# Kernel optimization log

Hardware: AMD Instinct MI355X
Metric: run time of the kernel (lower is better)

## Reference

```python
"""Two-layer hybrid DiT-style backbone over latent tokens with an un-noised context prefix.

Layer i uses token mixer (i mod 2): 0 = differential attention (Diff-Transformer) with
QK-norm and 2-D axial rotary on latent tokens, 1 = grouped FNet Fourier mixing.
Every layer is wrapped by a macaron pair of half-step SwiGLU FFNs, and every sub-layer
is pre-RMSNorm + adaLN (shift, scale, gate from SiLU(cond) through a per-layer linear map).
Latent tokens are conditioned on c, context tokens on the learned constant c_ctx; both
streams share all layer weights.

Inputs:  x (BATCH, SEQ, D_MODEL), c (BATCH, D_MODEL), ctx (BATCH, CTX_LEN, D_MODEL),
         c_ctx (D_MODEL,), plus per-layer parameters.
Output:  latent stream (BATCH, SEQ, D_MODEL).
"""
import math
import jax, jax.numpy as jnp
from jax import lax

D_MODEL = 1024
BATCH = 16
SEQ = 2048
DEPTH = 2

CTX_LEN = 256
GRID_W = 64
N_MIXERS = 2
N_HEADS = 8
HEAD_DIM = 64
V_DIM = 2 * HEAD_DIM
QK_WIDTH = N_HEADS * 2 * HEAD_DIM
V_WIDTH = N_HEADS * V_DIM
ROPE_THETA = 10000.0
ROPE_PAIRS = HEAD_DIM // 4
N_FOURIER_GROUPS = 4
FOURIER_GROUP = D_MODEL // N_FOURIER_GROUPS
D_FF = 2816
N_MOD = 9
Q_BLOCK = 128
EPS = 1e-6
N_ATTN_LAYERS = (DEPTH + N_MIXERS - 1) // N_MIXERS
N_FOURIER_LAYERS = DEPTH // N_MIXERS


def rms_norm(x, g):
    x32 = x.astype(jnp.float32)
    y = x32 * lax.rsqrt(jnp.mean(x32 * x32, axis=-1, keepdims=True) + EPS)
    return (y * g.astype(jnp.float32)).astype(x.dtype)


def modulate(h, shift, scale):
    return h * (1 + scale) + shift


def swiglu(h, w_gu, w_d):
    g, u = jnp.split(h @ w_gu, 2, axis=-1)
    return (jax.nn.silu(g) * u) @ w_d


def ada_params(cond, w_mod, b_mod):
    m = jax.nn.silu(cond) @ w_mod + b_mod
    m = m.reshape(m.shape[:-1] + (N_MOD, 1, D_MODEL))
    return [m[..., k, :, :] for k in range(N_MOD)]


def axial_rope_tables(n_tokens):
    rows = n_tokens // GRID_W
    row = jnp.repeat(jnp.arange(rows, dtype=jnp.float32), GRID_W)
    col = jnp.tile(jnp.arange(GRID_W, dtype=jnp.float32), rows)
    inv_freq = ROPE_THETA ** (-(jnp.arange(ROPE_PAIRS, dtype=jnp.float32) / ROPE_PAIRS))
    ang = jnp.concatenate([row[:, None] * inv_freq, col[:, None] * inv_freq], axis=-1)
    ang = ang.reshape(n_tokens, 2, ROPE_PAIRS)
    return jnp.cos(ang), jnp.sin(ang)


def apply_axial_rope(t, cos, sin):
    shp = t.shape
    t = t.reshape(shp[:-1] + (2, 2, ROPE_PAIRS))
    t1, t2 = t[..., 0, :], t[..., 1, :]
    cs = cos.astype(t.dtype)[:, None, None]
    sn = sin.astype(t.dtype)[:, None, None]
    out = jnp.stack([t1 * cs - t2 * sn, t2 * cs + t1 * sn], axis=-2)
    return out.reshape(shp)


def diff_attn_core(q, k, v, lam):
    s = jnp.einsum('bqhcd,bkhcd->bhcqk', q.astype(jnp.float32), k.astype(jnp.float32))
    p = jax.nn.softmax(s * (1.0 / math.sqrt(HEAD_DIM)), axis=-1)
    a = p[:, :, 0] - lam * p[:, :, 1]
    return jnp.einsum('bhqk,bkhe->bqhe', a.astype(v.dtype), v)


def split_qkv(h, w_qkv):
    b, n, _ = h.shape
    qkv = h @ w_qkv
    q = qkv[..., :QK_WIDTH].reshape(b, n, N_HEADS, 2, HEAD_DIM)
    k = qkv[..., QK_WIDTH:2 * QK_WIDTH].reshape(b, n, N_HEADS, 2, HEAD_DIM)
    v = qkv[..., 2 * QK_WIDTH:].reshape(b, n, N_HEADS, V_DIM)
    return q, k, v


def diff_head_out(o, sub_g, w_o, lambda_init):
    b, n = o.shape[:2]
    o = rms_norm(o, sub_g) * (1.0 - lambda_init)
    return o.reshape(b, n, V_WIDTH) @ w_o


def diff_attention(hx, hy, w_qkv, w_o, q_g, k_g, lq1, lk1, lq2, lk2, sub_g,
                   lambda_init, cos, sin, with_ctx_queries):
    b, n, _ = hx.shape
    lam = (jnp.exp(jnp.sum(lq1.astype(jnp.float32) * lk1.astype(jnp.float32)))
           - jnp.exp(jnp.sum(lq2.astype(jnp.float32) * lk2.astype(jnp.float32)))
           + lambda_init)
    q, k, v = split_qkv(hx, w_qkv)
    q = apply_axial_rope(rms_norm(q, q_g), cos, sin)
    k = apply_axial_rope(rms_norm(k, k_g), cos, sin)
    qy, ky, vy = split_qkv(hy, w_qkv)
    ky = rms_norm(ky, k_g)
    keys = jnp.concatenate([ky, k], axis=1)
    vals = jnp.concatenate([vy, v], axis=1)
    nb = n // Q_BLOCK
    qb = q.reshape(b, nb, Q_BLOCK, N_HEADS, 2, HEAD_DIM).swapaxes(0, 1)
    ob = lax.map(lambda qq: diff_attn_core(qq, keys, vals, lam), qb)
    o = ob.swapaxes(0, 1).reshape(b, n, N_HEADS, V_DIM)
    out_x = diff_head_out(o, sub_g, w_o, lambda_init)
    out_y = None
    if with_ctx_queries:
        qy = rms_norm(qy, q_g)
        oy = diff_attn_core(qy, ky, vy, lam)
        out_y = diff_head_out(oy, sub_g, w_o, lambda_init)
    return out_x, out_y


def fourier_mix(h, w_f):
    b, n, d = h.shape
    hg = h.astype(jnp.float32).reshape(b, n, N_FOURIER_GROUPS, FOURIER_GROUP)
    f = jnp.fft.fft2(hg, axes=(1, 3), norm="ortho").real
    return f.reshape(b, n, d).astype(h.dtype) @ w_f


def setup_inputs(seed: int = 0) -> dict:
    key = jax.random.key(seed)
    ks = jax.random.split(key, 24)
    nrm = jax.random.normal
    f32 = jnp.float32
    NA, NF = N_ATTN_LAYERS, N_FOURIER_LAYERS
    return {
        "x": nrm(ks[0], (BATCH, SEQ, D_MODEL), f32),
        "c": nrm(ks[1], (BATCH, D_MODEL), f32),
        "ctx": nrm(ks[2], (BATCH, CTX_LEN, D_MODEL), f32),
        "c_ctx": nrm(ks[3], (D_MODEL,), f32),
        "norm_g": 1.0 + 0.05 * nrm(ks[4], (DEPTH, 3, D_MODEL), f32),
        "w_mod": 0.5 * nrm(ks[5], (DEPTH, D_MODEL, N_MOD * D_MODEL), f32) * D_MODEL ** -0.5,
        "b_mod": 0.01 * nrm(ks[6], (DEPTH, N_MOD * D_MODEL), f32),
        "ffn1_w_gu": nrm(ks[7], (DEPTH, D_MODEL, 2 * D_FF), f32) * D_MODEL ** -0.5,
        "ffn1_w_d": nrm(ks[8], (DEPTH, D_FF, D_MODEL), f32) * D_FF ** -0.5,
        "ffn2_w_gu": nrm(ks[9], (DEPTH, D_MODEL, 2 * D_FF), f32) * D_MODEL ** -0.5,
        "ffn2_w_d": nrm(ks[10], (DEPTH, D_FF, D_MODEL), f32) * D_FF ** -0.5,
        "attn_w_qkv": nrm(ks[11], (NA, D_MODEL, 2 * QK_WIDTH + V_WIDTH), f32) * D_MODEL ** -0.5,
        "attn_w_o": nrm(ks[12], (NA, V_WIDTH, D_MODEL), f32) * V_WIDTH ** -0.5,
        "attn_q_g": 1.0 + 0.05 * nrm(ks[13], (NA, HEAD_DIM), f32),
        "attn_k_g": 1.0 + 0.05 * nrm(ks[14], (NA, HEAD_DIM), f32),
        "attn_lam_q1": 0.1 * nrm(ks[15], (NA, HEAD_DIM), f32),
        "attn_lam_k1": 0.1 * nrm(ks[16], (NA, HEAD_DIM), f32),
        "attn_lam_q2": 0.1 * nrm(ks[17], (NA, HEAD_DIM), f32),
        "attn_lam_k2": 0.1 * nrm(ks[18], (NA, HEAD_DIM), f32),
        "attn_sub_g": 1.0 + 0.05 * nrm(ks[19], (NA, V_DIM), f32),
        "fourier_w": nrm(ks[20], (NF, D_MODEL, D_MODEL), f32) * D_MODEL ** -0.5,
    }


def reference(x, c, ctx, c_ctx, norm_g, w_mod, b_mod, ffn1_w_gu, ffn1_w_d, ffn2_w_gu,
              ffn2_w_d, attn_w_qkv, attn_w_o, attn_q_g, attn_k_g, attn_lam_q1, attn_lam_k1,
              attn_lam_q2, attn_lam_k2, attn_sub_g, fourier_w):
    n_lat = x.shape[1]
    cos, sin = axial_rope_tables(n_lat)
    y = ctx
    for i in range(DEPTH):
        kind = i % N_MIXERS
        ctx_needed_after = any(j % N_MIXERS == 0 for j in range(i + 1, DEPTH))
        ctx_in_layer = ctx_needed_after or kind == 0
        mx = ada_params(c, w_mod[i], b_mod[i])
        x = x + 0.5 * mx[2] * swiglu(modulate(rms_norm(x, norm_g[i, 0]), mx[0], mx[1]),
                                     ffn1_w_gu[i], ffn1_w_d[i])
        if ctx_in_layer:
            my = ada_params(c_ctx, w_mod[i], b_mod[i])
            y = y + 0.5 * my[2] * swiglu(modulate(rms_norm(y, norm_g[i, 0]), my[0], my[1]),
                                         ffn1_w_gu[i], ffn1_w_d[i])
        hx = modulate(rms_norm(x, norm_g[i, 1]), mx[3], mx[4])
        if kind == 0:
            a = i // N_MIXERS
            hy = modulate(rms_norm(y, norm_g[i, 1]), my[3], my[4])
            lambda_init = 0.8 - 0.6 * math.exp(-0.3 * i)
            ox, oy = diff_attention(hx, hy, attn_w_qkv[a], attn_w_o[a], attn_q_g[a],
                                    attn_k_g[a], attn_lam_q1[a], attn_lam_k1[a],
                                    attn_lam_q2[a], attn_lam_k2[a], attn_sub_g[a],
                                    lambda_init, cos, sin, ctx_needed_after)
            x = x + mx[5] * ox
            if ctx_needed_after:
                y = y + my[5] * oy
        else:
            f = i // N_MIXERS
            x = x + mx[5] * fourier_mix(hx, fourier_w[f])
            if ctx_needed_after:
                hy = modulate(rms_norm(y, norm_g[i, 1]), my[3], my[4])
                y = y + my[5] * fourier_mix(hy, fourier_w[f])
        x = x + 0.5 * mx[8] * swiglu(modulate(rms_norm(x, norm_g[i, 2]), mx[6], mx[7]),
                                     ffn2_w_gu[i], ffn2_w_d[i])
        if ctx_needed_after:
            y = y + 0.5 * my[8] * swiglu(modulate(rms_norm(y, norm_g[i, 2]), my[6], my[7]),
                                         ffn2_w_gu[i], ffn2_w_d[i])
    return x
```

## Files before the change

### kernel.hip

```cpp
#include <hip/hip_runtime.h>
#include <hip/hip_cooperative_groups.h>
#include <cstdio>
#include <cstdint>
namespace cg = cooperative_groups;

#define LAS __attribute__((address_space(3)))
typedef unsigned short bf16;
typedef short bf16x8 __attribute__((ext_vector_type(8)));
typedef float f32x4 __attribute__((ext_vector_type(4)));
typedef float f32x2 __attribute__((ext_vector_type(2)));
typedef float f32x16 __attribute__((ext_vector_type(16)));
typedef unsigned u32x4 __attribute__((ext_vector_type(4)));
typedef unsigned u32x2 __attribute__((ext_vector_type(2)));
typedef __bf16 bf16x2_t __attribute__((ext_vector_type(2)));

__device__ __forceinline__ unsigned pk2(float lo, float hi) { f32x2 v = {lo, hi}; bf16x2_t b = __builtin_convertvector(v, bf16x2_t); return __builtin_bit_cast(unsigned, b); }
__device__ __forceinline__ float bf_lo(unsigned w) { return __uint_as_float(w << 16); }
__device__ __forceinline__ float bf_hi(unsigned w) { return __uint_as_float(w & 0xffff0000u); }
__device__ __forceinline__ float wave_sum(float v) {
#pragma unroll
    for (int o = 1; o < 64; o <<= 1) v += __shfl_xor(v, o);
    return v;
}

namespace pg8 {
#define PG8_LAS __attribute__((address_space(3)))
typedef unsigned short bf16_t;
constexpr int BM = 256, BK = 64, HALF = 128, HTB = HALF * BK * 2, STAGE_BYTES = 8 * HTB, NXCD = 8, WGM = 8;

__host__ __device__ __forceinline__ int lds_byte(int r, int c) { const int st = (r >> 4) * 2 + (c >> 5), rr = r & 15, cc = c & 31, ob = rr * 64 + cc * 2; return st * 1024 + (ob ^ (((ob >> 9) & 1) << 5)); }
__host__ __device__ __forceinline__ void stage_rc(int b, int& R, int& C) { const int st = b / 1024, sb = b % 1024, swz = sb ^ (((sb >> 9) & 1) << 5); R = (st >> 1) * 16 + swz / 64; C = (st & 1) * 32 + (swz % 64) / 2; }
__host__ __device__ __forceinline__ int perm32(int rho) { const int n = rho >> 4, i = rho & 15; return 8 * (i >> 2) + 4 * n + (i & 3); }

struct Unit { int pm, pn, g; };
struct Gemm { const bf16_t* A; const bf16_t* Bt; int K, lda, ldb; unsigned gstepA, gstepB; };

struct Order {
    int nM, nN, per, total, G, c, remapM, remapN;
    __device__ __forceinline__ void init(int nM_, int nN_, int nG_, int remapM_, int remapN_, int G_, int c_) { nM = nM_; nN = nN_; per = nM_ * nN_; total = per * nG_; remapM = remapM_; remapN = remapN_; G = G_; c = c_; }
    __device__ __forceinline__ bool next(int i, Unit& u) const {
        const long L = (long)i * G + c; if (L >= total) return false;
        int wgid = (int)L; { const int q = total / NXCD, r = total % NXCD, xcd = wgid % NXCD, off = wgid / NXCD; wgid = (xcd < r ? xcd * (q + 1) : r * (q + 1) + (xcd - r) * q) + off; }
        u.g = wgid / per; const int w = wgid % per;
        const int nig = WGM * nN, gid = w / nig, fm = gid * WGM, gsz = (nM - fm) < WGM ? (nM - fm) : WGM;
        int pm = fm + ((w % nig) % gsz), pn = (w % nig) / gsz;
        if (remapM) pm = (pm >> 3) * 9 + 1 + (pm & 7);
        if (remapN) pn = (pn >> 3) * 9 + 1 + (pn & 7);
        u.pm = pm; u.pn = pn; return true;
    }
    __device__ __forceinline__ void a_ready(const Unit&) const {}
    __device__ __forceinline__ void done(const Unit&) const {}
};

struct EpiBf16Split {
    static constexpr bool PERM = true, AFTER_DRAIN = false;
    bf16_t* O; int ldc; int split_cols; size_t split_stride;
    __device__ __forceinline__ void operator()(const f32x4 (&acc)[2][2][4][2], const Unit& u, int wr, int wc, int fr, int fq) const {
        const int row0 = u.pm * BM + wr * 64 + fr; int colt = u.pn * BM; bf16_t* base = O;
        { const int t = colt / split_cols; base += (size_t)t * split_stride; colt -= t * split_cols; }
        const int col0 = colt + wc * 32 + 8 * fq;
#pragma unroll
        for (int ai = 0; ai < 2; ++ai)
#pragma unroll
            for (int m = 0; m < 4; ++m) { bf16_t* rowp = base + (size_t)(row0 + ai * HALF + m * 16) * ldc + col0;
#pragma unroll
                for (int bj = 0; bj < 2; ++bj) { const f32x4 v0 = acc[ai][bj][m][0], v1 = acc[ai][bj][m][1];
                    u32x4 w; w.x = pk2(v0[0], v0[1]); w.y = pk2(v0[2], v0[3]); w.z = pk2(v1[0], v1[1]); w.w = pk2(v1[2], v1[3]);
                    *(u32x4*)(rowp + bj * HALF) = w; } }
    }
};
struct EpiSwiglu {
    static constexpr bool PERM = true, AFTER_DRAIN = false;
    bf16_t* O;
    __device__ __forceinline__ void operator()(const f32x4 (&acc)[2][2][4][2], const Unit& u, int wr, int wc, int fr, int fq) const {
        const int row0 = u.pm * BM + wr * 64 + fr, col0 = u.pn * HALF + wc * 32 + 8 * fq;
#pragma unroll
        for (int ai = 0; ai < 2; ++ai)
#pragma unroll
            for (int m = 0; m < 4; ++m) { bf16_t* rowp = O + (size_t)(row0 + ai * HALF + m * 16) * 2816 + col0;
                float v[8];
#pragma unroll
                for (int n = 0; n < 2; ++n)
#pragma unroll
                    for (int j = 0; j < 4; ++j) { const float g = acc[ai][0][m][n][j], uu = acc[ai][1][m][n][j];
                        v[4 * n + j] = g * uu * __builtin_amdgcn_rcpf(1.0f + __builtin_amdgcn_exp2f(-1.44269504089f * g)); }
                u32x4 w; w.x = pk2(v[0], v[1]); w.y = pk2(v[2], v[3]); w.z = pk2(v[4], v[5]); w.w = pk2(v[6], v[7]);
                *(u32x4*)rowp = w; }
    }
};
struct EpiGateRes {
    static constexpr bool PERM = false, AFTER_DRAIN = false;
    const float* resx; const float* resy; float* outx; float* outy; const float* ada; int kg; float coef;
    __device__ __forceinline__ void operator()(const f32x4 (&acc)[2][2][4][2], const Unit& u, int wr, int wc, int fr, int fq) const {
        const int b = u.pm / 9, j = u.pm % 9; const float* rb; float* ob; int s;
        if (j == 0) { const size_t off = (size_t)b * 256 * 1024; rb = resy + off; ob = outy + off; s = 16; }
        else { const size_t off = ((size_t)b * 2048 + (size_t)(j - 1) * 256) * 1024; rb = resx + off; ob = outx + off; s = b; }
        const float* gate = ada + (size_t)(s * 9 + kg) * 1024;
        const int row0 = wr * 64 + fr, col0 = u.pn * BM + wc * 32 + 4 * fq;
        f32x4 gv[2][2];
#pragma unroll
        for (int bj = 0; bj < 2; ++bj)
#pragma unroll
            for (int n = 0; n < 2; ++n) gv[bj][n] = *(const f32x4*)(gate + col0 + bj * HALF + n * 16) * coef;
#pragma unroll
        for (int ai = 0; ai < 2; ++ai)
#pragma unroll
            for (int m = 0; m < 4; ++m) { const size_t roff = (size_t)(row0 + ai * HALF + m * 16) * 1024 + col0;
#pragma unroll
                for (int bj = 0; bj < 2; ++bj)
#pragma unroll
                    for (int n = 0; n < 2; ++n) { const f32x4 r = *(const f32x4*)(rb + roff + bj * HALF + n * 16);
                        *(f32x4*)(ob + roff + bj * HALF + n * 16) = r + gv[bj][n] * acc[ai][bj][m][n]; } }
    }
};
struct EpiChan {
    static constexpr bool PERM = true, AFTER_DRAIN = false;
    bf16_t* XT;
    __device__ __forceinline__ void operator()(const f32x4 (&acc)[2][2][4][2], const Unit& u, int wr, int wc, int fr, int fq) const {
        const int b = u.pn / 9, jt = u.pn % 9 - 1;
        bf16_t* base = XT + (size_t)(b * 1024 + u.g * 256) * 4096 + u.pm * 2048 + jt * 256;
        const int row0 = wr * 64 + fr, col0 = wc * 32 + 8 * fq;
#pragma unroll
        for (int ai = 0; ai < 2; ++ai)
#pragma unroll
            for (int m = 0; m < 4; ++m) { bf16_t* rowp = base + (size_t)(row0 + ai * HALF + m * 16) * 4096 + col0;
#pragma unroll
                for (int bj = 0; bj < 2; ++bj) { const f32x4 v0 = acc[ai][bj][m][0], v1 = acc[ai][bj][m][1];
                    u32x4 w; w.x = pk2(v0[0], v0[1]); w.y = pk2(v0[2], v0[3]); w.z = pk2(v1[0], v1[1]); w.w = pk2(v1[2], v1[3]);
                    *(u32x4*)(rowp + bj * HALF) = w; } }
    }
};

template <class Epi, class Sched, bool ALIGN_EPI = true>
__device__ __forceinline__ void gemm_phase(PG8_LAS unsigned char* lds, const Gemm g, const Sched& S, const Epi& E) {
    int tid = threadIdx.x; asm volatile("" : "+v"(tid));
    const int wid = __builtin_amdgcn_readfirstlane(tid >> 6), lane = tid & 63, wr = wid >> 2, wc = wid & 3, fr = lane & 15, fq = lane >> 4;
    int K = g.K; asm volatile("" : "+s"(K));
    const int nt = K / BK;
    unsigned voffA[2], voffB[2];
#pragma unroll
    for (int i = 0; i < 2; ++i) { int R, C; stage_rc(tid * 16 + i * 8192, R, C); const int Rb = Epi::PERM ? ((R & ~31) + perm32(R & 31)) : R;
        voffA[i] = (unsigned)(R * g.lda + C) * 2u; voffB[i] = (unsigned)(Rb * g.ldb + C) * 2u; }
    const size_t kstep = (size_t)(BK * 2);
    const size_t hstepA = (size_t)HALF * g.lda * 2, hstepB = (size_t)HALF * g.ldb * 2;
    const size_t tstepA = 2 * hstepA, tstepB = 2 * hstepB;
    const unsigned ldsw = (unsigned)wid * 1024u;
    const int aoff = lds_byte(wr * 64 + fr, fq * 8), boff = lds_byte(wc * 32 + fr, fq * 8);
#define PG8_SA(b, h) (((b) * 2 + (h)) * HTB)
#define PG8_SB(b, h) ((4 + (b) * 2 + (h)) * HTB)
#define PG8_STAGE(bufoff, gbase, voff) do { _Pragma("unroll") for (int _i = 0; _i < 2; ++_i) \
        __builtin_amdgcn_global_load_lds((const unsigned*)((const char*)(gbase) + (voff)[_i]), (PG8_LAS unsigned*)(lds + (bufoff) + ldsw + _i * 8192), 16, 0, 0); } while (0)
#define PG8_LDA(dst, b, h) do { _Pragma("unroll") for (int m = 0; m < 4; ++m) _Pragma("unroll") for (int k = 0; k < 2; ++k) dst[m][k] = *(const PG8_LAS bf16x8*)(lds + PG8_SA(b, h) + aoff + m * 2048 + k * 1024); } while (0)
#define PG8_LDB(dst, b, h) do { _Pragma("unroll") for (int n = 0; n < 2; ++n) _Pragma("unroll") for (int k = 0; k < 2; ++k) dst[n][k] = *(const PG8_LAS bf16x8*)(lds + PG8_SB(b, h) + boff + n * 2048 + k * 1024); } while (0)
#define PG8_MMA(ai, bj, At, Bt) do { __builtin_amdgcn_s_setprio(1); _Pragma("unroll") for (int m = 0; m < 4; ++m) _Pragma("unroll") for (int n = 0; n < 2; ++n) _Pragma("unroll") for (int k = 0; k < 2; ++k) \
        acc[ai][bj][m][n] = __builtin_amdgcn_mfma_f32_16x16x32_bf16(Bt[n][k], At[m][k], acc[ai][bj][m][n], 0, 0, 0); __builtin_amdgcn_s_setprio(0); } while (0)
#define PG8_WAIT_V(n) asm volatile("s_waitcnt vmcnt(" #n ")" ::: "memory")
#define PG8_WAIT_L(n) asm volatile("s_waitcnt lgkmcnt(" #n ")" ::: "memory")
#define PG8_BAR __builtin_amdgcn_s_barrier()
#define PG8_SCHED __builtin_amdgcn_sched_barrier(0)
    Unit cur, nxt; int ui = 0;
    if (!S.next(0, cur)) return;
    f32x4 acc[2][2][4][2];
#pragma unroll
    for (int a = 0; a < 2; ++a)
#pragma unroll
        for (int b = 0; b < 2; ++b)
#pragma unroll
            for (int m = 0; m < 4; ++m)
#pragma unroll
                for (int n = 0; n < 2; ++n) acc[a][b][m][n] = (f32x4){0.f, 0.f, 0.f, 0.f};
    bf16x8 At[4][2], B0[2][2], B1[2][2];
    const char* cA = (const char*)g.A + (size_t)cur.pm * tstepA + (size_t)cur.g * g.gstepA; const char* cB = (const char*)g.Bt + (size_t)cur.pn * tstepB + (size_t)cur.g * g.gstepB;
    S.a_ready(cur);
    PG8_STAGE(PG8_SB(0, 0), cB, voffB); PG8_STAGE(PG8_SB(0, 1), cB + hstepB, voffB); PG8_STAGE(PG8_SA(0, 0), cA, voffA); PG8_STAGE(PG8_SA(0, 1), cA + hstepA, voffA);
    if (wr == 1) PG8_BAR;
    PG8_WAIT_V(2); PG8_BAR;
    PG8_STAGE(PG8_SB(1, 0), cB + kstep, voffB); PG8_STAGE(PG8_SA(1, 0), cA + kstep, voffA); PG8_STAGE(PG8_SB(1, 1), cB + hstepB + kstep, voffB);
    PG8_WAIT_V(6); PG8_BAR;
    for (;;) {
        const bool has_next = S.next(ui + 1, nxt);
        const char* nA = has_next ? (const char*)g.A + (size_t)nxt.pm * tstepA + (size_t)nxt.g * g.gstepA : cA; const char* nB = has_next ? (const char*)g.Bt + (size_t)nxt.pn * tstepB + (size_t)nxt.g * g.gstepB : cB;
        for (int t = 0; t < nt; t += 2) {
            const bool last = (t == nt - 2);
            const char* a1 = cA + (size_t)(t + 1) * kstep;
            const char* a2 = last ? nA : cA + (size_t)(t + 2) * kstep; const char* b2 = last ? nB : cB + (size_t)(t + 2) * kstep;
            const char* a3 = a2 + kstep; const char* b3 = b2 + kstep;
            if (last && has_next) S.a_ready(nxt);
            PG8_LDB(B0, 0, 0); PG8_LDB(B1, 0, 1); PG8_SCHED; PG8_LDA(At, 0, 0); PG8_STAGE(PG8_SA(1, 1), a1 + hstepA, voffA);
            PG8_WAIT_V(8); PG8_WAIT_L(0); PG8_BAR; PG8_MMA(0, 0, At, B0); PG8_MMA(0, 1, At, B1); PG8_BAR; PG8_SCHED;
            PG8_LDA(At, 0, 1); PG8_STAGE(PG8_SB(0, 0), b2, voffB); PG8_STAGE(PG8_SB(0, 1), b2 + hstepB, voffB); PG8_STAGE(PG8_SA(0, 0), a2, voffA);
            PG8_WAIT_V(8); PG8_WAIT_L(0); PG8_BAR; PG8_MMA(1, 0, At, B0); PG8_MMA(1, 1, At, B1); PG8_BAR; PG8_SCHED;
            PG8_LDB(B0, 1, 0); PG8_LDB(B1, 1, 1); PG8_SCHED; PG8_LDA(At, 1, 0); PG8_STAGE(PG8_SA(0, 1), a2 + hstepA, voffA);
            PG8_WAIT_V(8); PG8_WAIT_L(0); PG8_BAR; PG8_MMA(0, 0, At, B0); PG8_MMA(0, 1, At, B1); PG8_BAR; PG8_SCHED;
            PG8_LDA(At, 1, 1); PG8_STAGE(PG8_SB(1, 0), b3, voffB); PG8_STAGE(PG8_SB(1, 1), b3 + hstepB, voffB); PG8_STAGE(PG8_SA(1, 0), a3, voffA);
            PG8_WAIT_V(8); PG8_WAIT_L(0); PG8_BAR; PG8_MMA(1, 0, At, B0); PG8_MMA(1, 1, At, B1); PG8_BAR; PG8_SCHED;
        }
        if constexpr (ALIGN_EPI) { if (wr == 0) PG8_BAR; }
        E(acc, cur, wr, wc, fr, fq); S.done(cur);
        if (!has_next) break;
#pragma unroll
        for (int a = 0; a < 2; ++a)
#pragma unroll
            for (int b = 0; b < 2; ++b)
#pragma unroll
                for (int m = 0; m < 4; ++m)
#pragma unroll
                    for (int n = 0; n < 2; ++n) acc[a][b][m][n] = (f32x4){0.f, 0.f, 0.f, 0.f};
        cur = nxt; cA = nA; cB = nB; ++ui;
        if constexpr (ALIGN_EPI) { if (wr == 1) PG8_BAR; }
    }
    PG8_WAIT_V(0);
    if constexpr (!ALIGN_EPI) { if (wr == 0) PG8_BAR; }
    PG8_BAR;
#undef PG8_SA
#undef PG8_SB
#undef PG8_STAGE
#undef PG8_LDA
#undef PG8_LDB
#undef PG8_MMA
#undef PG8_WAIT_V
#undef PG8_WAIT_L
#undef PG8_BAR
#undef PG8_SCHED
}
}


#define XB_TMO      128
#define XB_XCNT(j)  (256  + 64 * (j))
#define XB_XSUB(j)  (1280 + 64 * (j))
#define XB_XGEN(j)  (2304 + 64 * (j))
#define XB_TOP      3328
#define XB_TOPGEN   3392
#define XCD_BAR_WORDS 3456
#define XB_SPIN_CAP (1u << 18)
__device__ __forceinline__ unsigned xb_ld(unsigned* p)              { return __hip_atomic_load(p, __ATOMIC_RELAXED, __HIP_MEMORY_SCOPE_AGENT); }
__device__ __forceinline__ unsigned xb_add(unsigned* p, unsigned v) { return __hip_atomic_fetch_add(p, v, __ATOMIC_RELAXED, __HIP_MEMORY_SCOPE_AGENT); }
__device__ __forceinline__ unsigned xb_xcc_id() { return (unsigned)__builtin_amdgcn_s_getreg((3 << 11) | 20) & 0xFu; }
#define XB_SPIN(cond, bar) do { unsigned _sp = 0; while (cond) { __builtin_amdgcn_s_sleep(1); \
    if ((++_sp & 255u) == 0u) { if (xb_ld(&(bar)[XB_TMO])) break; if (_sp > XB_SPIN_CAP) { atomicAdd(&(bar)[XB_TMO], 1u); break; } } } } while (0)
struct XcdBarrier { unsigned* bar; unsigned x; volatile LAS unsigned* st; };
__device__ __forceinline__ XcdBarrier xcd_barrier_post(unsigned* bar, volatile LAS unsigned* st) {
    XcdBarrier b; b.bar = bar; b.x = xb_xcc_id(); b.st = st;
    if (threadIdx.x == 0) (void)xb_add(&bar[XB_XCNT(b.x)], 1u);
    return b;
}
__device__ __forceinline__ void xcd_barrier_complete(unsigned* bar, unsigned x, unsigned& nloc, unsigned& nx) {
    const unsigned G = gridDim.x * gridDim.y * gridDim.z;
    unsigned sum, cnt, mine, sp = 0u;
    for (;;) {
        sum = 0u; cnt = 0u; mine = 0u;
#pragma unroll
        for (unsigned j = 0; j < 16; ++j) { const unsigned c = xb_ld(&bar[XB_XCNT(j)]); sum += c; cnt += (c > 0u) ? 1u : 0u; mine = (j == x) ? c : mine; }
        if (sum == G) break;
        __builtin_amdgcn_s_sleep(1);
        if ((++sp & 255u) == 0u) { if (xb_ld(&bar[XB_TMO])) break; if (sp > XB_SPIN_CAP) { atomicAdd(&bar[XB_TMO], 1u); break; } }
    }
    nloc = mine > 0u ? mine : 1u; nx = cnt > 0u ? cnt : 1u;
}
__device__ __forceinline__ void xcd_barrier(const XcdBarrier& b) {
    asm volatile("s_waitcnt vmcnt(0)" ::: "memory");
    __syncthreads();
    if (threadIdx.x == 0) {
        unsigned* bar = b.bar;
        __builtin_amdgcn_s_waitcnt(0);
        unsigned nloc = b.st[0], nx = b.st[1];
        if (nloc == 0u) { xcd_barrier_complete(bar, b.x, nloc, nx); b.st[0] = nloc; b.st[1] = nx; }
        const unsigned old = xb_add(&bar[XB_XSUB(b.x)], 1u);
        const unsigned gen = old / nloc;
        if (old + 1u == (gen + 1u) * nloc) {
            __builtin_amdgcn_fence(__ATOMIC_RELEASE, "agent");
            asm volatile("s_waitcnt vmcnt(0)" ::: "memory");
            const unsigned og = xb_add(&bar[XB_TOP], 1u);
            const unsigned tg = og / nx;
            if (og + 1u == (tg + 1u) * nx) xb_add(&bar[XB_TOPGEN], 1u);
            else XB_SPIN(xb_ld(&bar[XB_TOPGEN]) == tg, bar);
            __builtin_amdgcn_fence(__ATOMIC_ACQUIRE, "agent");
            xb_add(&bar[XB_XGEN(b.x)], 1u);
            asm volatile("s_waitcnt vmcnt(0)" ::: "memory");
        } else {
            XB_SPIN(xb_ld(&bar[XB_XGEN(b.x)]) == gen, bar);
            __builtin_amdgcn_fence(__ATOMIC_ACQUIRE, "agent");
            asm volatile("s_waitcnt vmcnt(0)" ::: "memory");
        }
    }
    __syncthreads();
}

constexpr int DM = 1024, NB = 16, SEQ = 2048, CTX = 256, TOK = 2304, MC = NB * TOK  , MX = NB * SEQ  , DFF = 2816, NGU = 5632, NMOD = 9216;
constexpr float EPS = 1e-6f;
constexpr float QSCALE = 0.125f * 1.44269504089f;
constexpr size_t MiB = 1u << 20;
constexpr size_t WS_ADA = 1 * MiB;
constexpr size_t WS_SCAL = 3 * MiB;
constexpr size_t WS_ROPE = 3 * MiB + 4096;
constexpr size_t WS_WGU = 4 * MiB;
constexpr size_t WS_WD = 48 * MiB;
constexpr size_t WS_WQKV = 70 * MiB;
constexpr size_t WS_WO = 76 * MiB;
constexpr size_t WS_WF = 78 * MiB;
constexpr size_t WS_DFTS = 80 * MiB;
constexpr size_t WS_DFTC = 96 * MiB;
constexpr size_t WS_Y1 = 98 * MiB;
constexpr size_t WS_HB = 114 * MiB;
constexpr size_t WS_BIG = 186 * MiB;
constexpr size_t WS_END = 402 * MiB;
constexpr size_t WGU_SZ = (size_t)NGU * DM * 2, WD_SZ = (size_t)DM * DFF * 2;
constexpr size_t QK_STRIDE = (size_t)MC * DM;
constexpr int LDS_BYTES = 147456;

__device__ __forceinline__ void transpose_item(const float* W, int K, int N, bf16* WT, bool gu, LAS float* scr, int item, int lane) {
    const int nblk = N / 64, kb = item / nblk, nb = item % nblk, k0 = 64 * kb, n0 = 64 * nb;
    int r0 = n0;
    if (gu) { const int jj = (n0 < DFF) ? n0 : n0 - DFF; r0 = (jj >> 7) * 256 + (jj & 127) + ((n0 < DFF) ? 0 : 128); }
    const int n4 = lane & 15, kr = lane >> 4;
    const float* wp = W + (size_t)(k0 + kr) * N + n0 + 4 * n4;
    f32x4 v[16];
#pragma unroll
    for (int i = 0; i < 16; ++i) v[i] = *(const f32x4*)(wp + (size_t)(4 * i) * N);
#pragma unroll
    for (int i = 0; i < 16; ++i) { LAS float* d = scr + (4 * i + kr) * 65 + 4 * n4; d[0] = v[i].x; d[1] = v[i].y; d[2] = v[i].z; d[3] = v[i].w; }
    asm volatile("s_waitcnt lgkmcnt(0)" ::: "memory");
    const int c = lane & 7;
#pragma unroll
    for (int j = 0; j < 8; ++j) { const int n = (lane >> 3) + 8 * j; const LAS float* q = scr + (8 * c) * 65 + n;
        u32x4 o; o.x = pk2(q[0 * 65], q[1 * 65]); o.y = pk2(q[2 * 65], q[3 * 65]); o.z = pk2(q[4 * 65], q[5 * 65]); o.w = pk2(q[6 * 65], q[7 * 65]);
        *(u32x4*)(WT + (size_t)(r0 + n) * K + k0 + 8 * c) = o; }
    asm volatile("s_waitcnt lgkmcnt(0)" ::: "memory");
}

struct Args { const float* in[21]; float* out; unsigned char* ws; int ph_lo, ph_hi; };

__device__ __forceinline__ void norm_phase(const float* xsrc, const float* ysrc, const float* gvec, const float* ada, int kshift, bf16* hb, bool with_ctx, int vcu, int NGW) {
    int tid = threadIdx.x; asm volatile("" : "+v"(tid));
    const int lane = tid & 63, gw = vcu * 8 + __builtin_amdgcn_readfirstlane(tid >> 6);
    const int nrows = with_ctx ? MC : MX;
    for (int i = gw; i < nrows; i += NGW) {
        int b, j;
        if (with_ctx) { b = i / TOK; j = i % TOK; } else { b = i >> 11; j = 256 + (i & 2047); }
        const float* src; int s;
        if (j < CTX) { src = ysrc + ((size_t)b * CTX + j) * DM; s = 16; } else { src = xsrc + ((size_t)b * SEQ + (j - CTX)) * DM; s = b; }
        const f32x4* xr = (const f32x4*)src + lane;
        f32x4 v[4]; float ss = 0.f;
#pragma unroll
        for (int q = 0; q < 4; ++q) { v[q] = xr[64 * q]; ss += (v[q].x * v[q].x + v[q].y * v[q].y) + (v[q].z * v[q].z + v[q].w * v[q].w); }
        const float rstd = rsqrtf(wave_sum(ss) * (1.f / DM) + EPS);
        const f32x4* gp = (const f32x4*)gvec + lane; const f32x4* shp = (const f32x4*)(ada + (size_t)(s * 9 + kshift) * DM) + lane; const f32x4* scp = shp + DM / 4;
        u32x2* o8 = (u32x2*)(hb + ((size_t)b * TOK + j) * DM) + lane;
#pragma unroll
        for (int q = 0; q < 4; ++q) { const f32x4 gg = gp[64 * q], sh = shp[64 * q], sc = scp[64 * q];
            const f32x4 o = v[q] * rstd * gg * (sc + 1.0f) + sh;
            u32x2 w; w.x = pk2(o.x, o.y); w.y = pk2(o.z, o.w); o8[64 * q] = w; }
    }
}

__device__ __forceinline__ void ada_phase(LAS unsigned char* lds, const float* c, const float* c_ctx, const float* w_mod, const float* b_mod, float* ada, int G, int bid) {
    int tid = threadIdx.x; asm volatile("" : "+v"(tid));
    LAS float* sc = (LAS float*)lds;
    LAS float* red = (LAS float*)(lds + 17 * 1024 * 4);
    for (int i = tid; i < 17 * 1024; i += 512) { const int s = i >> 10, k = i & 1023; const float v = (s < 16) ? c[s * 1024 + k] : c_ctx[k]; sc[i] = v / (1.0f + __expf(-v)); }
    __syncthreads();
    const int lane = tid & 63, w = tid >> 6, n4 = lane & 15, kr = lane >> 4;
    for (int item = bid; item < 288; item += G) {
        const int layer = item / 144, c0 = (item % 144) * 64;
        const float* W = w_mod + (size_t)layer * 1024 * NMOD + (size_t)(w * 128 + kr) * NMOD + c0 + 4 * n4;
        const LAS float* scp = sc + w * 128 + kr;
        f32x4 acc[17];
#pragma unroll
        for (int s = 0; s < 17; ++s) acc[s] = (f32x4){0.f, 0.f, 0.f, 0.f};
#pragma unroll 4
        for (int st = 0; st < 32; ++st) { const f32x4 wv = *(const f32x4*)(W + (size_t)(4 * st) * NMOD);
#pragma unroll
            for (int s = 0; s < 17; ++s) acc[s] += wv * scp[s * 1024 + 4 * st]; }
#pragma unroll
        for (int s = 0; s < 17; ++s)
#pragma unroll
            for (int e = 0; e < 4; ++e) { float v = acc[s][e]; v += __shfl_xor(v, 16); v += __shfl_xor(v, 32); if (lane < 16) red[(w * 17 + s) * 64 + 4 * n4 + e] = v; }
        __syncthreads();
        for (int o = tid; o < 17 * 64; o += 512) { const int s = o >> 6, cc = o & 63; float sum = 0.f;
#pragma unroll
            for (int q = 0; q < 8; ++q) sum += red[(q * 17 + s) * 64 + cc];
            ada[(size_t)(layer * 17 + s) * NMOD + c0 + cc] = sum + b_mod[layer * NMOD + c0 + cc]; }
        __syncthreads();
    }
}

__device__ __forceinline__ void qknorm_phase(bf16* Qr, bf16* Kr, const float* qg, const float* kg, const f32x2* rope, int vcu, int NGW) {
    int tid = threadIdx.x; asm volatile("" : "+v"(tid));
    const int lane = tid & 63, gw = vcu * 8 + __builtin_amdgcn_readfirstlane(tid >> 6);
    for (int it = gw; it < MC * 2; it += NGW) {
        const int r = it >> 1, which = it & 1, b = r / TOK, j = r % TOK;
        if (j < CTX && which == 0) continue;
        bf16* p = (which ? Kr : Qr) + (size_t)r * DM + lane * 16;
        const u32x4 w0 = *(const u32x4*)p, w1 = *(const u32x4*)(p + 8);
        float v[16];
        v[0] = bf_lo(w0.x); v[1] = bf_hi(w0.x); v[2] = bf_lo(w0.y); v[3] = bf_hi(w0.y); v[4] = bf_lo(w0.z); v[5] = bf_hi(w0.z); v[6] = bf_lo(w0.w); v[7] = bf_hi(w0.w);
        v[8] = bf_lo(w1.x); v[9] = bf_hi(w1.x); v[10] = bf_lo(w1.y); v[11] = bf_hi(w1.y); v[12] = bf_lo(w1.z); v[13] = bf_hi(w1.z); v[14] = bf_lo(w1.w); v[15] = bf_hi(w1.w);
        float ss = 0.f;
#pragma unroll
        for (int i = 0; i < 16; ++i) ss += v[i] * v[i];
        ss += __shfl_xor(ss, 1); ss += __shfl_xor(ss, 2);
        const float rstd = rsqrtf(ss * (1.f / 64.f) + EPS);
        const float* gn = (which ? kg : qg) + (lane & 3) * 16;
#pragma unroll
        for (int i = 0; i < 16; ++i) v[i] = v[i] * rstd * gn[i];
        if (j >= CTX) {
            const int pos = j - CTX, axis = (lane >> 1) & 1, half = lane & 1;
            const f32x2* cs = rope + ((size_t)pos * 2 + axis) * 16;
#pragma unroll
            for (int i = 0; i < 16; ++i) { const float pv = __shfl_xor(v[i], 1); const f32x2 t = cs[i];
                v[i] = half ? (v[i] * t.x + pv * t.y) : (v[i] * t.x - pv * t.y); }
        }
        if (which == 0) {
#pragma unroll
            for (int i = 0; i < 16; ++i) v[i] *= QSCALE;
        }
        u32x4 o0, o1;
        o0.x = pk2(v[0], v[1]); o0.y = pk2(v[2], v[3]); o0.z = pk2(v[4], v[5]); o0.w = pk2(v[6], v[7]);
        o1.x = pk2(v[8], v[9]); o1.y = pk2(v[10], v[11]); o1.z = pk2(v[12], v[13]); o1.w = pk2(v[14], v[15]);
        *(u32x4*)p = o0; *(u32x4*)(p + 8) = o1;
    }
}

constexpr int AT_ROW = 144, AT_BUF = 256 * AT_ROW  , AT_X = 0, AT_OUT = 2 * AT_BUF  , AT_OROW = 272;
__device__ __forceinline__ int crow(int i, int h) { return (i & 3) + 8 * (i >> 2) + 4 * h; }
__device__ __forceinline__ void attn_phase(LAS unsigned char* lds, const bf16* Q, const bf16* Kt, const bf16* VT, bf16* O, const float* sub_g, float lam, float cref, float out_scale, int G, int bid) {
    int tid = threadIdx.x; asm volatile("" : "+v"(tid));
    const int lane = tid & 63, r = lane & 31, h = lane >> 5, wid = __builtin_amdgcn_readfirstlane(tid >> 6), c = wid & 1, qg = wid >> 1;
    const int vcu = (G % 8 == 0) ? (bid % 8) * (G / 8) + bid / 8 : bid;
    const int srow = tid >> 3, spart = tid & 7;
    const int rsw = (r & 19) | ((r & 4) << 1) | ((r & 8) >> 1);
    const int koff = (c * 64 + rsw) * AT_ROW + h * 16, voff = (128 + r) * AT_ROW + h * 16;
    for (int unit = vcu; unit < NB * 8 * 16; unit += G) {
        const int bh = unit >> 4, qb = unit & 15, b = bh >> 3, hh = bh & 7, q0 = qb * 128;
        const bf16* qp = Q + ((size_t)b * TOK + CTX + q0 + qg * 32 + r) * DM + hh * 128 + c * 64 + h * 8;
        bf16x8 qf[4];
#pragma unroll
        for (int d0 = 0; d0 < 4; ++d0) qf[d0] = *(const bf16x8*)(qp + d0 * 16);
        const bf16* kg0 = Kt + ((size_t)b * TOK + srow) * DM + hh * 128 + spart * 8;
        const bf16* vg0 = VT + ((size_t)(b * 1024 + hh * 128 + srow)) * TOK + spart * 8;
        f32x16 o[4];
#pragma unroll
        for (int d = 0; d < 4; ++d)
#pragma unroll
            for (int i = 0; i < 16; ++i) o[d][i] = 0.f;
        float lsum = 0.f;
        u32x4 st[4];
        st[0] = *(const u32x4*)(kg0); st[1] = *(const u32x4*)(kg0 + 64); st[2] = *(const u32x4*)(vg0); st[3] = *(const u32x4*)(vg0 + (size_t)64 * TOK);
#pragma unroll
        for (int i = 0; i < 4; ++i) *(LAS u32x4*)(lds + (srow + 64 * i) * AT_ROW + spart * 16) = st[i];
        __syncthreads();
        for (int t = 0; t < TOK / 64; ++t) {
            const int buf = (t & 1) * AT_BUF;
            if (t + 1 < TOK / 64) { const bf16* kg = kg0 + (size_t)(t + 1) * 64 * DM; const bf16* vg = vg0 + (t + 1) * 64;
                st[0] = *(const u32x4*)(kg); st[1] = *(const u32x4*)(kg + 64); st[2] = *(const u32x4*)(vg); st[3] = *(const u32x4*)(vg + (size_t)64 * TOK); }
            bf16x8 pf[2][2];
#pragma unroll
            for (int blk = 0; blk < 2; ++blk) {
                f32x16 s;
#pragma unroll
                for (int i = 0; i < 16; ++i) s[i] = -cref;
#pragma unroll
                for (int d0 = 0; d0 < 4; ++d0) { const bf16x8 kf = *(const LAS bf16x8*)(lds + buf + koff + blk * 32 * AT_ROW + d0 * 32);
                    s = __builtin_amdgcn_mfma_f32_32x32x16_bf16(kf, qf[d0], s, 0, 0, 0); }
#pragma unroll
                for (int i = 0; i < 16; ++i) { s[i] = __builtin_amdgcn_exp2f(s[i]); lsum += s[i]; }
#pragma unroll
                for (int sx = 0; sx < 2; ++sx) { u32x4 w; w.x = pk2(s[8 * sx], s[8 * sx + 1]); w.y = pk2(s[8 * sx + 2], s[8 * sx + 3]); w.z = pk2(s[8 * sx + 4], s[8 * sx + 5]); w.w = pk2(s[8 * sx + 6], s[8 * sx + 7]);
                    pf[blk][sx] = __builtin_bit_cast(bf16x8, w); }
            }
#pragma unroll
            for (int dvb = 0; dvb < 4; ++dvb)
#pragma unroll
                for (int blk = 0; blk < 2; ++blk)
#pragma unroll
                    for (int sx = 0; sx < 2; ++sx) { const bf16x8 vf = *(const LAS bf16x8*)(lds + buf + voff + dvb * 32 * AT_ROW + blk * 64 + sx * 32);
                        o[dvb] = __builtin_amdgcn_mfma_f32_32x32x16_bf16(vf, pf[blk][sx], o[dvb], 0, 0, 0); }
            if (t + 1 < TOK / 64) {
#pragma unroll
                for (int i = 0; i < 4; ++i) *(LAS u32x4*)(lds + (AT_BUF - buf) + (srow + 64 * i) * AT_ROW + spart * 16) = st[i];
            }
            __syncthreads();
        }
        const float l = lsum + __shfl_xor(lsum, 32);
        LAS float* X = (LAS float*)(lds + AT_X);
        if (c == 1) { const float f = lam / l;
#pragma unroll
            for (int dvb = 0; dvb < 4; ++dvb)
#pragma unroll
                for (int i = 0; i < 16; ++i) X[(qg * 128 + dvb * 32 + crow(i, h)) * 32 + r] = o[dvb][i] * f; }
        __syncthreads();
        if (c == 0) { const float f = 1.0f / l; float ss = 0.f;
#pragma unroll
            for (int dvb = 0; dvb < 4; ++dvb)
#pragma unroll
                for (int i = 0; i < 16; ++i) { const float v = o[dvb][i] * f - X[(qg * 128 + dvb * 32 + crow(i, h)) * 32 + r]; o[dvb][i] = v; ss += v * v; }
            ss += __shfl_xor(ss, 32);
            const float rstd = rsqrtf(ss * (1.f / 128.f) + EPS) * out_scale;
#pragma unroll
            for (int dvb = 0; dvb < 4; ++dvb)
#pragma unroll
                for (int i4 = 0; i4 < 4; ++i4) { const int dv = dvb * 32 + 8 * i4 + 4 * h; const f32x4 sg = *(const f32x4*)(sub_g + dv);
                    u32x2 w; w.x = pk2(o[dvb][4 * i4] * rstd * sg.x, o[dvb][4 * i4 + 1] * rstd * sg.y); w.y = pk2(o[dvb][4 * i4 + 2] * rstd * sg.z, o[dvb][4 * i4 + 3] * rstd * sg.w);
                    *(LAS u32x2*)(lds + AT_OUT + (qg * 32 + r) * AT_OROW + dv * 2) = w; } }
        __syncthreads();
#pragma unroll
        for (int i = 0; i < 4; ++i) { const int ch = tid + 512 * i, row = ch >> 4, part = ch & 15;
            const u32x4 v = *(const LAS u32x4*)(lds + AT_OUT + row * AT_OROW + part * 16);
            *(u32x4*)(O + ((size_t)b * TOK + CTX + q0 + row) * DM + hh * 128 + part * 8) = v; }
    }
    __syncthreads();
}

__global__ void __launch_bounds__(512, 2) fwd_kernel(Args args) {
    extern __shared__ __attribute__((aligned(16))) unsigned char lds_raw[];
    LAS unsigned char* lds = (LAS unsigned char*)lds_raw;
    cg::grid_group grid = cg::this_grid();
    const int tid = threadIdx.x, lane = tid & 63, wave = __builtin_amdgcn_readfirstlane(tid >> 6);
    const int G = gridDim.x, bid = blockIdx.x;
    const int vcu = (G % 8 == 0) ? (bid % 8) * (G / 8) + bid / 8 : bid;
    const int gw = vcu * 8 + wave, NGW = G * 8;
    unsigned char* ws = args.ws;
    const float* x_in = args.in[0]; const float* c_in = args.in[1]; const float* ctx_in = args.in[2]; const float* c_ctx = args.in[3];
    const float* norm_g = args.in[4]; const float* w_mod = args.in[5]; const float* b_mod = args.in[6];

    const float* w_qkv = args.in[11]; const float* w_o = args.in[12]; const float* q_g = args.in[13]; const float* k_g = args.in[14];
    const float* lq1 = args.in[15]; const float* lk1 = args.in[16]; const float* lq2 = args.in[17]; const float* lk2 = args.in[18];
    const float* sub_g = args.in[19]; const float* w_f = args.in[20];
    float* out = args.out;
    float* ada = (float*)(ws + WS_ADA); float* scal = (float*)(ws + WS_SCAL); f32x2* rope = (f32x2*)(ws + WS_ROPE);
    bf16* WQKV = (bf16*)(ws + WS_WQKV); bf16* WO = (bf16*)(ws + WS_WO); bf16* WF = (bf16*)(ws + WS_WF);
    bf16* DFTS = (bf16*)(ws + WS_DFTS); bf16* DFTC = (bf16*)(ws + WS_DFTC);
    float* Y1 = (float*)(ws + WS_Y1); bf16* HB = (bf16*)(ws + WS_HB); bf16* BIG = (bf16*)(ws + WS_BIG);
    const int lo = args.ph_lo, hi = args.ph_hi;
    int ph = 0;
    unsigned* barw = (unsigned*)ws;
    volatile LAS unsigned* bst = (volatile LAS unsigned*)(lds + LDS_BYTES - 64);
    if (tid < 2) bst[tid] = 0u;
    if (bid == 0) { for (int i = tid; i < XCD_BAR_WORDS; i += 512) __hip_atomic_store(barw + i, 0u, __ATOMIC_RELAXED, __HIP_MEMORY_SCOPE_AGENT); }
    __syncthreads();
    XcdBarrier xbar; xbar.bar = barw; xbar.x = 0; xbar.st = bst;
#ifndef REP_MASK
#define REP_MASK 0
#endif
#define NREP(k) (((REP_MASK >> (k)) & 1) ? 2 : 1)
#define RUN() (lo <= ph && ph < hi)
#define SEAM() do { if (lo <= ph && ph + 1 < hi) { if (ph == 0) { grid.sync(); xbar = xcd_barrier_post(barw, bst); } else { xcd_barrier(xbar); if ((REP_MASK >> 6) & 1) { xcd_barrier(xbar); } } } ++ph; } while (0)

    if (RUN()) for (int rep = 0; rep < NREP(0); ++rep) {
        if (rep) grid.sync();
        for (int r2 = 0; r2 < NREP(8); ++r2) ada_phase(lds, c_in, c_ctx, w_mod, b_mod, ada, G, bid);
        LAS float* scr = (LAS float*)(lds + wave * 16640);
        constexpr int I_GU = 16 * 88, I_D = 44 * 16, I_QKV = 16 * 48, I_O = 16 * 16;
        constexpr int NITEMS = 4 * I_GU + 4 * I_D + I_QKV + 2 * I_O;
        for (int r2 = 0; r2 < NREP(9); ++r2)
        for (int it = gw; it < NITEMS; it += NGW) {
            int q = it;
            if (q < 4 * I_GU) { const int f = q / I_GU; transpose_item(((f & 1) ? args.in[9] : args.in[7]) + (size_t)(f >> 1) * DM * NGU, DM, NGU, (bf16*)(ws + WS_WGU + f * WGU_SZ), true, scr, q % I_GU, lane); continue; } q -= 4 * I_GU;
            if (q < 4 * I_D) { const int f = q / I_D; transpose_item(((f & 1) ? args.in[10] : args.in[8]) + (size_t)(f >> 1) * DFF * DM, DFF, DM, (bf16*)(ws + WS_WD + f * WD_SZ), false, scr, q % I_D, lane); continue; } q -= 4 * I_D;
            if (q < I_QKV) { transpose_item(w_qkv, DM, 3072, WQKV, false, scr, q, lane); continue; } q -= I_QKV;
            if (q < I_O) { transpose_item(w_o, DM, DM, WO, false, scr, q, lane); continue; } q -= I_O;
            transpose_item(w_f, DM, DM, WF, false, scr, q, lane);
        }
        const int gt = vcu * 512 + tid, NGT = G * 512;
        for (int r2 = 0; r2 < NREP(10); ++r2)
        for (int i = gt; i < 2048 * 512; i += NGT) { const int k = i >> 9, j0 = (i & 511) * 8; const bool isS = j0 >= 2048; const int jj = j0 & 2047;
            float v[8];
#pragma unroll
            for (int e = 0; e < 8; ++e) { const int idx = (k * (jj + e)) & 2047; float sn, cs; sincospif((float)idx * (1.0f / 1024.0f), &sn, &cs); v[e] = (isS ? -sn : cs) * 0.02209708691f; }
            u32x4 w; w.x = pk2(v[0], v[1]); w.y = pk2(v[2], v[3]); w.z = pk2(v[4], v[5]); w.w = pk2(v[6], v[7]);
            *(u32x4*)(DFTS + (size_t)k * 4096 + j0) = w; }
        for (int i = gt; i < 512 * 32; i += NGT) { const int f = i >> 5, c0 = (i & 31) * 8; const bool isS = f >= 256; const int ff = f & 255;
            float v[8];
#pragma unroll
            for (int e = 0; e < 8; ++e) { const int idx = (ff * (c0 + e)) & 255; float sn, cs; sincospif((float)idx * (1.0f / 128.0f), &sn, &cs); v[e] = (isS ? sn : cs) * 0.0625f; }
            u32x4 w; w.x = pk2(v[0], v[1]); w.y = pk2(v[2], v[3]); w.z = pk2(v[4], v[5]); w.w = pk2(v[6], v[7]);
            *(u32x4*)(DFTC + (size_t)f * 256 + c0) = w; }
        for (int i = gt; i < 2048 * 32; i += NGT) { const int pos = i >> 5, axis = (i >> 4) & 1, p = i & 15;
            const float inv_freq = powf(10000.0f, -((float)p / 16.0f)); const float ang = (float)(axis ? (pos & 63) : (pos >> 6)) * inv_freq;
            float sn, cs; sincosf(ang, &sn, &cs); rope[i] = (f32x2){cs, sn}; }
        if (bid == 0 && wave == 0) {
            float p1 = wave_sum(lq1[lane] * lk1[lane]), p2 = wave_sum(lq2[lane] * lk2[lane]);
            float mq = fabsf(q_g[lane]), mk = fabsf(k_g[lane]);
#pragma unroll
            for (int o = 1; o < 64; o <<= 1) { mq = fmaxf(mq, __shfl_xor(mq, o)); mk = fmaxf(mk, __shfl_xor(mk, o)); }
            if (lane == 0) { scal[0] = expf(p1) - expf(p2) + 0.2f; scal[1] = 8.0f * mq * mk * 1.44269504089f; }
        }
    }
    SEAM();

    for (int fi = 0; fi < 4; ++fi) {
        const int layer = fi >> 1, which = fi & 1;
        const bool with_ctx = (fi == 0);
        const float* adaL = ada + (size_t)layer * 17 * NMOD;
        const float* xres = (fi == 0) ? x_in : out;
        if (RUN()) for (int rep = 0; rep < NREP(1); ++rep) norm_phase(xres, ctx_in, norm_g + (size_t)(layer * 3 + which * 2) * DM, adaL, which * 6, HB, with_ctx, vcu, NGW);
        SEAM();
        if (RUN()) for (int rep = 0; rep < NREP(2); ++rep) {
            if (rep) xcd_barrier(xbar);
            pg8::Gemm g{HB, (const bf16*)(ws + WS_WGU + fi * WGU_SZ), DM, DM, DM, 0u, 0u};
            pg8::Order S; S.init(with_ctx ? 144 : 128, 22, 1, with_ctx ? 0 : 1, 0, G, bid);
            pg8::EpiSwiglu E{BIG};
            pg8::gemm_phase<pg8::EpiSwiglu, pg8::Order>(lds, g, S, E);
        }
        SEAM();
        if (RUN()) {
            pg8::Gemm g{BIG, (const bf16*)(ws + WS_WD + fi * WD_SZ), DFF, DFF, DFF, 0u, 0u};
            pg8::Order S; S.init(with_ctx ? 144 : 128, 4, 1, with_ctx ? 0 : 1, 0, G, bid);
            pg8::EpiGateRes E{xres, ctx_in, out, Y1, adaL, which * 6 + 2, 0.5f};
            pg8::gemm_phase<pg8::EpiGateRes, pg8::Order>(lds, g, S, E);
        }
        SEAM();
        if (which == 0) {
            if (RUN()) for (int rep = 0; rep < NREP(7); ++rep) norm_phase(out, Y1, norm_g + (size_t)(layer * 3 + 1) * DM, adaL, 3, HB, layer == 0, vcu, NGW);
            SEAM();
            if (layer == 0) {
                if (RUN()) for (int rep = 0; rep < NREP(5); ++rep) {
                    if (rep) xcd_barrier(xbar);
                    for (int v = 0; v < 2; ++v) {
                        pg8::Gemm g; pg8::Order S; pg8::EpiBf16Split E;
                        if (v == 0) { g = pg8::Gemm{HB, WQKV, DM, DM, DM, 0u, 0u}; S.init(144, 8, 1, 0, 0, G, bid); E = pg8::EpiBf16Split{BIG, DM, DM, QK_STRIDE}; }
                        else { g = pg8::Gemm{WQKV + (size_t)2048 * DM, HB, DM, DM, DM, 0u, 0u}; S.init(4, 144, 1, 0, 0, G, bid); E = pg8::EpiBf16Split{BIG + 2 * QK_STRIDE, TOK, TOK, (size_t)1024 * TOK}; }
                        pg8::gemm_phase<pg8::EpiBf16Split, pg8::Order>(lds, g, S, E);
                    }
                }
                SEAM();
                if (RUN()) qknorm_phase(BIG, BIG + QK_STRIDE, q_g, k_g, rope, vcu, NGW);
                SEAM();
                if (RUN()) for (int rep = 0; rep < NREP(3); ++rep) attn_phase(lds, BIG, BIG + QK_STRIDE, BIG + 2 * QK_STRIDE, HB, sub_g, scal[0], scal[1], 0.8f, G, bid);
                SEAM();
            } else {
                if (RUN()) for (int rep = 0; rep < NREP(4); ++rep) {
                    if (rep) xcd_barrier(xbar);
                    pg8::Gemm g{DFTC, HB, 256, 256, DM, 0u, 512u};
                    pg8::Order S; S.init(2, 128, 4, 0, 1, G, bid);
                    pg8::EpiChan E{BIG};
                    pg8::gemm_phase<pg8::EpiChan, pg8::Order>(lds, g, S, E);
                }
                SEAM();
                if (RUN()) for (int rep = 0; rep < NREP(4); ++rep) {
                    if (rep) xcd_barrier(xbar);
                    pg8::Gemm g{DFTS, BIG, 4096, 4096, 4096, 0u, 0u};
                    pg8::Order S; S.init(8, 64, 1, 0, 0, G, bid);
                    pg8::EpiBf16Split E{HB + (size_t)CTX * DM, DM, DM, (size_t)TOK * DM};
                    pg8::gemm_phase<pg8::EpiBf16Split, pg8::Order>(lds, g, S, E);
                }
                SEAM();
            }
            if (RUN()) {
                pg8::Gemm g{HB, layer == 0 ? WO : WF, DM, DM, DM, 0u, 0u};
                pg8::Order S; S.init(128, 4, 1, 1, 0, G, bid);
                pg8::EpiGateRes E{out, ctx_in, out, Y1, adaL, 5, 1.0f};
                pg8::gemm_phase<pg8::EpiGateRes, pg8::Order>(lds, g, S, E);
            }
            SEAM();
        }
    }
#undef RUN
#undef SEAM
}

extern "C" void kernel_launch(void* const* d_in, const int* in_sizes, int n_in, void* d_out, int out_size, void* d_ws, size_t ws_size, hipStream_t stream) {
    static int grid = 0;
    if (grid == 0) {
        if (n_in != 21 || ws_size < WS_END) { fprintf(stderr, "kernel_launch: unexpected n_in %d / ws %zu\n", n_in, ws_size); grid = -1; return; }
        int dev = 0, cus = 0, per_cu = 0;
        hipGetDevice(&dev); hipDeviceGetAttribute(&cus, hipDeviceAttributeMultiprocessorCount, dev);
        if (hipFuncSetAttribute((const void*)fwd_kernel, hipFuncAttributeMaxDynamicSharedMemorySize, LDS_BYTES) != hipSuccess) { fprintf(stderr, "kernel_launch: hipFuncSetAttribute failed\n"); grid = -1; return; }
        if (hipOccupancyMaxActiveBlocksPerMultiprocessor(&per_cu, (const void*)fwd_kernel, 512, LDS_BYTES) != hipSuccess || per_cu < 1) { fprintf(stderr, "kernel_launch: occupancy query gave %d\n", per_cu); per_cu = 1; }
        (void)hipGetLastError();
        grid = cus * per_cu;
    }
    if (grid < 0) return;
    Args a{};
    for (int i = 0; i < 21; ++i) a.in[i] = (const float*)d_in[i];
    a.out = (float*)d_out; a.ws = (unsigned char*)d_ws; a.ph_lo = 0; a.ph_hi = 1000;
    void* kargs[] = {&a};
    hipError_t e = hipLaunchCooperativeKernel((const void*)fwd_kernel, dim3(grid), dim3(512), kargs, LDS_BYTES, stream);
    if (e != hipSuccess) fprintf(stderr, "cooperative launch failed: %s (grid %d)\n", hipGetErrorString(e), grid);
}
```

Measured before the change: 4.016 ms.

## Exploit real-input DFT symmetry to halve Fourier mixing GEMMs; reduce register pressure

The Fourier layer now folds token pairs p and SEQ-p into even/odd sums and differences during the norm pass. This halves the channel-DFT GEMM (one M tile instead of two) and the sequence DFT GEMM (K 2048 instead of 4096). The Nyquist/DC token's contribution is computed separately as a small vector term and added in a new epilogue. Alongside this, kernel arguments are read through the kernarg pointer instead of being held in registers, lane id comes from mbcnt, and wave reductions use ds_swizzle/permlane32_swap to cut VGPR/SGPR pressure. The risks are the extra special-case path and the added bf16 rounding of the summed pairs.

```diff
diff --git a/kernel.hip b/kernel.hip
--- a/kernel.hip
+++ b/kernel.hip
@@ -17,11 +17,51 @@
 __device__ __forceinline__ unsigned pk2(float lo, float hi) { f32x2 v = {lo, hi}; bf16x2_t b = __builtin_convertvector(v, bf16x2_t); return __builtin_bit_cast(unsigned, b); }
 __device__ __forceinline__ float bf_lo(unsigned w) { return __uint_as_float(w << 16); }
 __device__ __forceinline__ float bf_hi(unsigned w) { return __uint_as_float(w & 0xffff0000u); }
-__device__ __forceinline__ float wave_sum(float v) {
-#pragma unroll
-    for (int o = 1; o < 64; o <<= 1) v += __shfl_xor(v, o);
-    return v;
-}
+__device__ __forceinline__ int lane_id_v() { int l; asm volatile("v_mbcnt_lo_u32_b32 %0, -1, 0\n\tv_mbcnt_hi_u32_b32 %0, -1, %0" : "=v"(l)); return l; }
+template <int M> __device__ __forceinline__ float shx(float v) { return __builtin_bit_cast(float, __builtin_amdgcn_ds_swizzle(__builtin_bit_cast(int, v), (M << 10) | 0x1f)); }
+__device__ __forceinline__ float add_x32(float v) { const unsigned u = __builtin_bit_cast(unsigned, v); auto rr = __builtin_amdgcn_permlane32_swap(u, u, false, false); return __uint_as_float(rr[0]) + __uint_as_float(rr[1]); }
+__device__ __forceinline__ float wave_sum(float v) { v += shx<1>(v); v += shx<2>(v); v += shx<4>(v); v += shx<8>(v); v += shx<16>(v); return add_x32(v); }
+
+constexpr int DM = 1024, NB = 16, SEQ = 2048, CTX = 256, TOK = 2304, MC = NB * TOK  , MX = NB * SEQ  , DFF = 2816, NGU = 5632, NMOD = 9216;
+constexpr float EPS = 1e-6f;
+constexpr float QSCALE = 0.125f * 1.44269504089f;
+constexpr size_t MiB = 1u << 20;
+constexpr size_t WS_ADA = 1 * MiB;
+constexpr size_t WS_SCAL = 3 * MiB;
+constexpr size_t WS_ROPE = 3 * MiB + 4096;
+constexpr size_t WS_H1024 = 3 * MiB + 640 * 1024;
+constexpr size_t WS_T = 3 * MiB + 768 * 1024;
+constexpr size_t WS_WGU = 4 * MiB;
+constexpr size_t WS_WD = 48 * MiB;
+constexpr size_t WS_WQKV = 70 * MiB;
+constexpr size_t WS_WO = 76 * MiB;
+constexpr size_t WS_WF = 78 * MiB;
+constexpr size_t WS_DFTS = 80 * MiB;
+constexpr size_t WS_DFTC = 96 * MiB;
+constexpr size_t WS_Y1 = 98 * MiB;
+constexpr size_t WS_HB = 114 * MiB;
+constexpr size_t WS_BIG = 186 * MiB;
+constexpr size_t WS_END = 402 * MiB;
+constexpr size_t WGU_SZ = (size_t)NGU * DM * 2, WD_SZ = (size_t)DM * DFF * 2;
+constexpr size_t QK_STRIDE = (size_t)MC * DM;
+constexpr int LDS_BYTES = 147456;
+
+struct Args { const float* in[21]; float* out; unsigned char* ws; int ph_lo, ph_hi; };
+typedef const __attribute__((address_space(4))) Args* KArgs;
+#define KA() ({ KArgs _p = (KArgs)__builtin_amdgcn_kernarg_segment_ptr(); asm volatile("" : "+s"(_p)); _p; })
+#define P_WS   (ka->ws)
+#define P_OUT  (ka->out)
+#define P_ADA  ((float*)(ka->ws + WS_ADA))
+#define P_SCAL ((float*)(ka->ws + WS_SCAL))
+#define P_ROPE ((f32x2*)(ka->ws + WS_ROPE))
+#define P_WQKV ((bf16*)(ka->ws + WS_WQKV))
+#define P_WO   ((bf16*)(ka->ws + WS_WO))
+#define P_WF   ((bf16*)(ka->ws + WS_WF))
+#define P_DFTS ((bf16*)(ka->ws + WS_DFTS))
+#define P_DFTC ((bf16*)(ka->ws + WS_DFTC))
+#define P_Y1   ((float*)(ka->ws + WS_Y1))
+#define P_HB   ((bf16*)(ka->ws + WS_HB))
+#define P_BIG  ((bf16*)(ka->ws + WS_BIG))
 
 namespace pg8 {
 #define PG8_LAS __attribute__((address_space(3)))
@@ -36,8 +76,9 @@
 struct Gemm { const bf16_t* A; const bf16_t* Bt; int K, lda, ldb; unsigned gstepA, gstepB; };
 
 struct Order {
-    int nM, nN, per, total, G, c, remapM, remapN;
-    __device__ __forceinline__ void init(int nM_, int nN_, int nG_, int remapM_, int remapN_, int G_, int c_) { nM = nM_; nN = nN_; per = nM_ * nN_; total = per * nG_; remapM = remapM_; remapN = remapN_; G = G_; c = c_; }
+    int nM, nN, per, total, G, c, remapM, remapN, chan;
+    __device__ __forceinline__ void init(int nM_, int nN_, int nG_, int remapM_, int remapN_, int G_, int c_) { asm volatile("" : "+s"(c_), "+s"(G_));
+        nM = nM_; nN = nN_; per = nM_ * nN_; total = per * nG_; remapM = remapM_; remapN = remapN_; G = G_; c = c_; chan = 0; }
     __device__ __forceinline__ bool next(int i, Unit& u) const {
         const long L = (long)i * G + c; if (L >= total) return false;
         int wgid = (int)L; { const int q = total / NXCD, r = total % NXCD, xcd = wgid % NXCD, off = wgid / NXCD; wgid = (xcd < r ? xcd * (q + 1) : r * (q + 1) + (xcd - r) * q) + off; }
@@ -46,6 +87,7 @@
         int pm = fm + ((w % nig) % gsz), pn = (w % nig) / gsz;
         if (remapM) pm = (pm >> 3) * 9 + 1 + (pm & 7);
         if (remapN) pn = (pn >> 3) * 9 + 1 + (pn & 7);
+        if (chan) pm = ((pn % 9) - 1) >> 2;
         u.pm = pm; u.pn = pn; return true;
     }
     __device__ __forceinline__ void a_ready(const Unit&) const {}
@@ -90,12 +132,13 @@
 };
 struct EpiGateRes {
     static constexpr bool PERM = false, AFTER_DRAIN = false;
-    const float* resx; const float* resy; float* outx; float* outy; const float* ada; int kg; float coef;
+    int first; int layer; int kg; float coef;
     __device__ __forceinline__ void operator()(const f32x4 (&acc)[2][2][4][2], const Unit& u, int wr, int wc, int fr, int fq) const {
+        KArgs ka = KA();
         const int b = u.pm / 9, j = u.pm % 9; const float* rb; float* ob; int s;
-        if (j == 0) { const size_t off = (size_t)b * 256 * 1024; rb = resy + off; ob = outy + off; s = 16; }
-        else { const size_t off = ((size_t)b * 2048 + (size_t)(j - 1) * 256) * 1024; rb = resx + off; ob = outx + off; s = b; }
-        const float* gate = ada + (size_t)(s * 9 + kg) * 1024;
+        if (j == 0) { const size_t off = (size_t)b * 256 * 1024; rb = ka->in[2] + off; ob = P_Y1 + off; s = 16; }
+        else { const size_t off = ((size_t)b * 2048 + (size_t)(j - 1) * 256) * 1024; rb = (first ? ka->in[0] : (const float*)P_OUT) + off; ob = P_OUT + off; s = b; }
+        const float* gate = P_ADA + (size_t)layer * 17 * NMOD + (size_t)(s * 9 + kg) * 1024;
         const int row0 = wr * 64 + fr, col0 = u.pn * BM + wc * 32 + 4 * fq;
         f32x4 gv[2][2];
 #pragma unroll
@@ -118,31 +161,54 @@
     bf16_t* XT;
     __device__ __forceinline__ void operator()(const f32x4 (&acc)[2][2][4][2], const Unit& u, int wr, int wc, int fr, int fq) const {
         const int b = u.pn / 9, jt = u.pn % 9 - 1;
-        bf16_t* base = XT + (size_t)(b * 1024 + u.g * 256) * 4096 + u.pm * 2048 + jt * 256;
+        bf16_t* base = XT + (size_t)(b * 1024 + u.g * 256) * 2048 + jt * 256;
         const int row0 = wr * 64 + fr, col0 = wc * 32 + 8 * fq;
 #pragma unroll
         for (int ai = 0; ai < 2; ++ai)
 #pragma unroll
-            for (int m = 0; m < 4; ++m) { bf16_t* rowp = base + (size_t)(row0 + ai * HALF + m * 16) * 4096 + col0;
+            for (int m = 0; m < 4; ++m) { bf16_t* rowp = base + (size_t)(row0 + ai * HALF + m * 16) * 2048 + col0;
 #pragma unroll
                 for (int bj = 0; bj < 2; ++bj) { const f32x4 v0 = acc[ai][bj][m][0], v1 = acc[ai][bj][m][1];
                     u32x4 w; w.x = pk2(v0[0], v0[1]); w.y = pk2(v0[2], v0[3]); w.z = pk2(v1[0], v1[1]); w.w = pk2(v1[2], v1[3]);
                     *(u32x4*)(rowp + bj * HALF) = w; } }
     }
 };
+struct EpiSeq {
+    static constexpr bool PERM = true, AFTER_DRAIN = false;
+    bf16_t* O; const float* T;
+    __device__ __forceinline__ void operator()(const f32x4 (&acc)[2][2][4][2], const Unit& u, int wr, int wc, int fr, int fq) const {
+        const int row0 = u.pm * BM + wr * 64 + fr; const int colt = u.pn * BM; const int b = colt >> 10;
+        bf16_t* base = O + (size_t)b * 2304 * 1024;
+        const int col0 = (colt & 1023) + wc * 32 + 8 * fq;
+        const float sg = (fr & 1) ? -1.0f : 1.0f;
+        f32x4 tv[2][2];
+#pragma unroll
+        for (int bj = 0; bj < 2; ++bj)
+#pragma unroll
+            for (int n = 0; n < 2; ++n) tv[bj][n] = *(const f32x4*)(T + colt + wc * 32 + 8 * fq + bj * HALF + 4 * n) * sg;
+#pragma unroll
+        for (int ai = 0; ai < 2; ++ai)
+#pragma unroll
+            for (int m = 0; m < 4; ++m) { bf16_t* rowp = base + (size_t)(row0 + ai * HALF + m * 16) * 1024 + col0;
+#pragma unroll
+                for (int bj = 0; bj < 2; ++bj) { const f32x4 v0 = acc[ai][bj][m][0] + tv[bj][0], v1 = acc[ai][bj][m][1] + tv[bj][1];
+                    u32x4 w; w.x = pk2(v0[0], v0[1]); w.y = pk2(v0[2], v0[3]); w.z = pk2(v1[0], v1[1]); w.w = pk2(v1[2], v1[3]);
+                    *(u32x4*)(rowp + bj * HALF) = w; } }
+    }
+};
 
 template <class Epi, class Sched, bool ALIGN_EPI = true>
-__device__ __forceinline__ void gemm_phase(PG8_LAS unsigned char* lds, const Gemm g, const Sched& S, const Epi& E) {
-    int tid = threadIdx.x; asm volatile("" : "+v"(tid));
+__device__ __forceinline__ void gemm_phase(PG8_LAS unsigned char* lds, const Gemm g, const Sched& S, const Epi& E, int wv) {
+    const int tid = wv * 64 + lane_id_v();
     const int wid = __builtin_amdgcn_readfirstlane(tid >> 6), lane = tid & 63, wr = wid >> 2, wc = wid & 3, fr = lane & 15, fq = lane >> 4;
-    int K = g.K; asm volatile("" : "+s"(K));
+    int K = g.K, lda = g.lda, ldb = g.ldb; asm volatile("" : "+s"(K), "+s"(lda), "+s"(ldb));
     const int nt = K / BK;
     unsigned voffA[2], voffB[2];
 #pragma unroll
     for (int i = 0; i < 2; ++i) { int R, C; stage_rc(tid * 16 + i * 8192, R, C); const int Rb = Epi::PERM ? ((R & ~31) + perm32(R & 31)) : R;
-        voffA[i] = (unsigned)(R * g.lda + C) * 2u; voffB[i] = (unsigned)(Rb * g.ldb + C) * 2u; }
+        voffA[i] = (unsigned)(R * lda + C) * 2u; voffB[i] = (unsigned)(Rb * ldb + C) * 2u; }
     const size_t kstep = (size_t)(BK * 2);
-    const size_t hstepA = (size_t)HALF * g.lda * 2, hstepB = (size_t)HALF * g.ldb * 2;
+    const size_t hstepA = (size_t)HALF * lda * 2, hstepB = (size_t)HALF * ldb * 2;
     const size_t tstepA = 2 * hstepA, tstepB = 2 * hstepB;
     const unsigned ldsw = (unsigned)wid * 1024u;
     const int aoff = lds_byte(wr * 64 + fr, fq * 8), boff = lds_byte(wc * 32 + fr, fq * 8);
@@ -240,9 +306,9 @@
 #define XB_SPIN(cond, bar) do { unsigned _sp = 0; while (cond) { __builtin_amdgcn_s_sleep(1); \
     if ((++_sp & 255u) == 0u) { if (xb_ld(&(bar)[XB_TMO])) break; if (_sp > XB_SPIN_CAP) { atomicAdd(&(bar)[XB_TMO], 1u); break; } } } } while (0)
 struct XcdBarrier { unsigned* bar; unsigned x; volatile LAS unsigned* st; };
-__device__ __forceinline__ XcdBarrier xcd_barrier_post(unsigned* bar, volatile LAS unsigned* st) {
+__device__ __forceinline__ XcdBarrier xcd_barrier_post(unsigned* bar, volatile LAS unsigned* st, bool t0) {
     XcdBarrier b; b.bar = bar; b.x = xb_xcc_id(); b.st = st;
-    if (threadIdx.x == 0) (void)xb_add(&bar[XB_XCNT(b.x)], 1u);
+    if (t0) (void)xb_add(&bar[XB_XCNT(b.x)], 1u);
     return b;
 }
 __device__ __forceinline__ void xcd_barrier_complete(unsigned* bar, unsigned x, unsigned& nloc, unsigned& nx) {
@@ -258,10 +324,10 @@
     }
     nloc = mine > 0u ? mine : 1u; nx = cnt > 0u ? cnt : 1u;
 }
-__device__ __forceinline__ void xcd_barrier(const XcdBarrier& b) {
+__device__ __forceinline__ void xcd_barrier(const XcdBarrier& b, bool t0) {
     asm volatile("s_waitcnt vmcnt(0)" ::: "memory");
     __syncthreads();
-    if (threadIdx.x == 0) {
+    if (t0) {
         unsigned* bar = b.bar;
         __builtin_amdgcn_s_waitcnt(0);
         unsigned nloc = b.st[0], nx = b.st[1];
@@ -287,28 +353,6 @@
     __syncthreads();
 }
 
-constexpr int DM = 1024, NB = 16, SEQ = 2048, CTX = 256, TOK = 2304, MC = NB * TOK  , MX = NB * SEQ  , DFF = 2816, NGU = 5632, NMOD = 9216;
-constexpr float EPS = 1e-6f;
-constexpr float QSCALE = 0.125f * 1.44269504089f;
-constexpr size_t MiB = 1u << 20;
-constexpr size_t WS_ADA = 1 * MiB;
-constexpr size_t WS_SCAL = 3 * MiB;
-constexpr size_t WS_ROPE = 3 * MiB + 4096;
-constexpr size_t WS_WGU = 4 * MiB;
-constexpr size_t WS_WD = 48 * MiB;
-constexpr size_t WS_WQKV = 70 * MiB;
-constexpr size_t WS_WO = 76 * MiB;
-constexpr size_t WS_WF = 78 * MiB;
-constexpr size_t WS_DFTS = 80 * MiB;
-constexpr size_t WS_DFTC = 96 * MiB;
-constexpr size_t WS_Y1 = 98 * MiB;
-constexpr size_t WS_HB = 114 * MiB;
-constexpr size_t WS_BIG = 186 * MiB;
-constexpr size_t WS_END = 402 * MiB;
-constexpr size_t WGU_SZ = (size_t)NGU * DM * 2, WD_SZ = (size_t)DM * DFF * 2;
-constexpr size_t QK_STRIDE = (size_t)MC * DM;
-constexpr int LDS_BYTES = 147456;
-
 __device__ __forceinline__ void transpose_item(const float* W, int K, int N, bf16* WT, bool gu, LAS float* scr, int item, int lane) {
     const int nblk = N / 64, kb = item / nblk, nb = item % nblk, k0 = 64 * kb, n0 = 64 * nb;
     int r0 = n0;
@@ -329,10 +373,9 @@
     asm volatile("s_waitcnt lgkmcnt(0)" ::: "memory");
 }
 
-struct Args { const float* in[21]; float* out; unsigned char* ws; int ph_lo, ph_hi; };
-
-__device__ __forceinline__ void norm_phase(const float* xsrc, const float* ysrc, const float* gvec, const float* ada, int kshift, bf16* hb, bool with_ctx, int vcu, int NGW) {
-    int tid = threadIdx.x; asm volatile("" : "+v"(tid));
+
+__device__ __forceinline__ void norm_phase(const float* xsrc, const float* ysrc, const float* gvec, const float* ada, int kshift, bf16* hb, bool with_ctx, int vcu, int NGW, int wv) {
+    const int tid = wv * 64 + lane_id_v(); asm volatile("" : "+s"(vcu), "+s"(NGW));
     const int lane = tid & 63, gw = vcu * 8 + __builtin_amdgcn_readfirstlane(tid >> 6);
     const int nrows = with_ctx ? MC : MX;
     for (int i = gw; i < nrows; i += NGW) {
@@ -354,8 +397,32 @@
     }
 }
 
-__device__ __forceinline__ void ada_phase(LAS unsigned char* lds, const float* c, const float* c_ctx, const float* w_mod, const float* b_mod, float* ada, int G, int bid) {
-    int tid = threadIdx.x; asm volatile("" : "+v"(tid));
+__device__ __forceinline__ void norm_fourier_phase(const float* xsrc, const float* gvec, const float* ada, bf16* hb, float* h1024, int vcu, int NGW, int wv) {
+    const int tid = wv * 64 + lane_id_v(); asm volatile("" : "+s"(vcu), "+s"(NGW));
+    const int lane = tid & 63, gw = vcu * 8 + __builtin_amdgcn_readfirstlane(tid >> 6);
+    for (int i = gw; i < NB * 1024; i += NGW) {
+        const int b = i >> 10, p = i & 1023, p2 = p ? (SEQ - p) : (SEQ / 2);
+        const f32x4* xa = (const f32x4*)(xsrc + ((size_t)b * SEQ + p) * DM) + lane; const f32x4* xb = (const f32x4*)(xsrc + ((size_t)b * SEQ + p2) * DM) + lane;
+        f32x4 va[4], vb[4]; float sa = 0.f, sb = 0.f;
+#pragma unroll
+        for (int q = 0; q < 4; ++q) { va[q] = xa[64 * q]; vb[q] = xb[64 * q];
+            sa += (va[q].x * va[q].x + va[q].y * va[q].y) + (va[q].z * va[q].z + va[q].w * va[q].w); sb += (vb[q].x * vb[q].x + vb[q].y * vb[q].y) + (vb[q].z * vb[q].z + vb[q].w * vb[q].w); }
+        const float ra = rsqrtf(wave_sum(sa) * (1.f / DM) + EPS), rb = rsqrtf(wave_sum(sb) * (1.f / DM) + EPS);
+        const f32x4* gp = (const f32x4*)gvec + lane; const f32x4* shp = (const f32x4*)(ada + (size_t)(b * 9 + 3) * DM) + lane; const f32x4* scp = shp + DM / 4;
+        u32x2* oe = (u32x2*)(hb + ((size_t)b * TOK + CTX + p) * DM) + lane; u32x2* oo = (u32x2*)(hb + ((size_t)b * TOK + CTX + 1024 + p) * DM) + lane;
+        f32x4* hs = (f32x4*)(h1024 + (size_t)b * DM) + lane;
+#pragma unroll
+        for (int q = 0; q < 4; ++q) { const f32x4 gg = gp[64 * q] * (scp[64 * q] + 1.0f), sh = shp[64 * q];
+            const f32x4 ha = va[q] * ra * gg + sh, hbv = vb[q] * rb * gg + sh;
+            f32x4 e, o;
+            if (p) { e = ha + hbv; o = ha - hbv; } else { e = ha; o = (f32x4){0.f, 0.f, 0.f, 0.f}; hs[64 * q] = hbv; }
+            u32x2 we, wo; we.x = pk2(e.x, e.y); we.y = pk2(e.z, e.w); wo.x = pk2(o.x, o.y); wo.y = pk2(o.z, o.w);
+            oe[64 * q] = we; oo[64 * q] = wo; }
+    }
+}
+
+__device__ __forceinline__ void ada_phase(LAS unsigned char* lds, const float* c, const float* c_ctx, const float* w_mod, const float* b_mod, float* ada, int G, int bid, int wv) {
+    const int tid = wv * 64 + lane_id_v();
     LAS float* sc = (LAS float*)lds;
     LAS float* red = (LAS float*)(lds + 17 * 1024 * 4);
     for (int i = tid; i < 17 * 1024; i += 512) { const int s = i >> 10, k = i & 1023; const float v = (s < 16) ? c[s * 1024 + k] : c_ctx[k]; sc[i] = v / (1.0f + __expf(-v)); }
@@ -385,8 +452,8 @@
     }
 }
 
-__device__ __forceinline__ void qknorm_phase(bf16* Qr, bf16* Kr, const float* qg, const float* kg, const f32x2* rope, int vcu, int NGW) {
-    int tid = threadIdx.x; asm volatile("" : "+v"(tid));
+__device__ __forceinline__ void qknorm_phase(bf16* Qr, bf16* Kr, const float* qg, const float* kg, const f32x2* rope, int vcu, int NGW, int wv) {
+    const int tid = wv * 64 + lane_id_v(); asm volatile("" : "+s"(vcu), "+s"(NGW));
     const int lane = tid & 63, gw = vcu * 8 + __builtin_amdgcn_readfirstlane(tid >> 6);
     for (int it = gw; it < MC * 2; it += NGW) {
         const int r = it >> 1, which = it & 1, b = r / TOK, j = r % TOK;
@@ -399,7 +466,7 @@
         float ss = 0.f;
 #pragma unroll
         for (int i = 0; i < 16; ++i) ss += v[i] * v[i];
-        ss += __shfl_xor(ss, 1); ss += __shfl_xor(ss, 2);
+        ss += shx<1>(ss); ss += shx<2>(ss);
         const float rstd = rsqrtf(ss * (1.f / 64.f) + EPS);
         const float* gn = (which ? kg : qg) + (lane & 3) * 16;
 #pragma unroll
@@ -408,7 +475,7 @@
             const int pos = j - CTX, axis = (lane >> 1) & 1, half = lane & 1;
             const f32x2* cs = rope + ((size_t)pos * 2 + axis) * 16;
 #pragma unroll
-            for (int i = 0; i < 16; ++i) { const float pv = __shfl_xor(v[i], 1); const f32x2 t = cs[i];
+            for (int i = 0; i < 16; ++i) { const float pv = shx<1>(v[i]); const f32x2 t = cs[i];
                 v[i] = half ? (v[i] * t.x + pv * t.y) : (v[i] * t.x - pv * t.y); }
         }
         if (which == 0) {
@@ -422,15 +489,22 @@
     }
 }
 
-constexpr int AT_ROW = 144, AT_BUF = 256 * AT_ROW  , AT_X = 0, AT_OUT = 2 * AT_BUF  , AT_OROW = 272;
+constexpr int AT_ROW = 144, AT_SLOT = 128 * AT_ROW  , AT_K = 0, AT_V = 3 * AT_SLOT  , AT_X = 0, AT_OUT = 5 * AT_SLOT  , AT_OROW = 272;
 __device__ __forceinline__ int crow(int i, int h) { return (i & 3) + 8 * (i >> 2) + 4 * h; }
-__device__ __forceinline__ void attn_phase(LAS unsigned char* lds, const bf16* Q, const bf16* Kt, const bf16* VT, bf16* O, const float* sub_g, float lam, float cref, float out_scale, int G, int bid) {
-    int tid = threadIdx.x; asm volatile("" : "+v"(tid));
+#define MFMA32(a, b, c) __builtin_amdgcn_mfma_f32_32x32x16_bf16((a), (b), (c), 0, 0, 0)
+__device__ __forceinline__ void attn_phase(LAS unsigned char* lds, const bf16* Q, const bf16* Kt, const bf16* VT, bf16* O, float out_scale, int G, int bid, int wv) {
+    const int tid = wv * 64 + lane_id_v();
     const int lane = tid & 63, r = lane & 31, h = lane >> 5, wid = __builtin_amdgcn_readfirstlane(tid >> 6), c = wid & 1, qg = wid >> 1;
+    asm volatile("" : "+s"(bid), "+s"(G));
     const int vcu = (G % 8 == 0) ? (bid % 8) * (G / 8) + bid / 8 : bid;
     const int srow = tid >> 3, spart = tid & 7;
     const int rsw = (r & 19) | ((r & 4) << 1) | ((r & 8) >> 1);
-    const int koff = (c * 64 + rsw) * AT_ROW + h * 16, voff = (128 + r) * AT_ROW + h * 16;
+    const int koff = AT_K + (c * 64 + rsw) * AT_ROW + h * 16, voff = AT_V + r * AT_ROW + h * 16;
+    const int sdst = srow * AT_ROW + spart * 16;
+    constexpr int NT = TOK / 64;
+    f32x16 zero16;
+#pragma unroll
+    for (int i = 0; i < 16; ++i) zero16[i] = 0.f;
     for (int unit = vcu; unit < NB * 8 * 16; unit += G) {
         const int bh = unit >> 4, qb = unit & 15, b = bh >> 3, hh = bh & 7, q0 = qb * 128;
         const bf16* qp = Q + ((size_t)b * TOK + CTX + q0 + qg * 32 + r) * DM + hh * 128 + c * 64 + h * 8;
@@ -444,45 +518,66 @@
         for (int d = 0; d < 4; ++d)
 #pragma unroll
             for (int i = 0; i < 16; ++i) o[d][i] = 0.f;
-        float lsum = 0.f;
-        u32x4 st[4];
-        st[0] = *(const u32x4*)(kg0); st[1] = *(const u32x4*)(kg0 + 64); st[2] = *(const u32x4*)(vg0); st[3] = *(const u32x4*)(vg0 + (size_t)64 * TOK);
-#pragma unroll
-        for (int i = 0; i < 4; ++i) *(LAS u32x4*)(lds + (srow + 64 * i) * AT_ROW + spart * 16) = st[i];
+        float lsum0 = 0.f, lsum1 = 0.f;
+        u32x4 stK[2], stV[2];
+        {
+            const u32x4 a0 = *(const u32x4*)(kg0), a1 = *(const u32x4*)(kg0 + 64), b0 = *(const u32x4*)(kg0 + (size_t)64 * DM), b1 = *(const u32x4*)(kg0 + (size_t)64 * DM + 64);
+            const u32x4 v0 = *(const u32x4*)(vg0), v1 = *(const u32x4*)(vg0 + (size_t)64 * TOK);
+            *(LAS u32x4*)(lds + AT_K + sdst) = a0; *(LAS u32x4*)(lds + AT_K + 64 * AT_ROW + sdst) = a1;
+            *(LAS u32x4*)(lds + AT_K + AT_SLOT + sdst) = b0; *(LAS u32x4*)(lds + AT_K + AT_SLOT + 64 * AT_ROW + sdst) = b1;
+            *(LAS u32x4*)(lds + AT_V + sdst) = v0; *(LAS u32x4*)(lds + AT_V + 64 * AT_ROW + sdst) = v1;
+        }
         __syncthreads();
-        for (int t = 0; t < TOK / 64; ++t) {
-            const int buf = (t & 1) * AT_BUF;
-            if (t + 1 < TOK / 64) { const bf16* kg = kg0 + (size_t)(t + 1) * 64 * DM; const bf16* vg = vg0 + (t + 1) * 64;
-                st[0] = *(const u32x4*)(kg); st[1] = *(const u32x4*)(kg + 64); st[2] = *(const u32x4*)(vg); st[3] = *(const u32x4*)(vg + (size_t)64 * TOK); }
-            bf16x8 pf[2][2];
-#pragma unroll
-            for (int blk = 0; blk < 2; ++blk) {
-                f32x16 s;
-#pragma unroll
-                for (int i = 0; i < 16; ++i) s[i] = -cref;
-#pragma unroll
-                for (int d0 = 0; d0 < 4; ++d0) { const bf16x8 kf = *(const LAS bf16x8*)(lds + buf + koff + blk * 32 * AT_ROW + d0 * 32);
-                    s = __builtin_amdgcn_mfma_f32_32x32x16_bf16(kf, qf[d0], s, 0, 0, 0); }
-#pragma unroll
-                for (int i = 0; i < 16; ++i) { s[i] = __builtin_amdgcn_exp2f(s[i]); lsum += s[i]; }
-#pragma unroll
-                for (int sx = 0; sx < 2; ++sx) { u32x4 w; w.x = pk2(s[8 * sx], s[8 * sx + 1]); w.y = pk2(s[8 * sx + 2], s[8 * sx + 3]); w.z = pk2(s[8 * sx + 4], s[8 * sx + 5]); w.w = pk2(s[8 * sx + 6], s[8 * sx + 7]);
-                    pf[blk][sx] = __builtin_bit_cast(bf16x8, w); }
-            }
-#pragma unroll
-            for (int dvb = 0; dvb < 4; ++dvb)
-#pragma unroll
-                for (int blk = 0; blk < 2; ++blk)
-#pragma unroll
-                    for (int sx = 0; sx < 2; ++sx) { const bf16x8 vf = *(const LAS bf16x8*)(lds + buf + voff + dvb * 32 * AT_ROW + blk * 64 + sx * 32);
-                        o[dvb] = __builtin_amdgcn_mfma_f32_32x32x16_bf16(vf, pf[blk][sx], o[dvb], 0, 0, 0); }
-            if (t + 1 < TOK / 64) {
-#pragma unroll
-                for (int i = 0; i < 4; ++i) *(LAS u32x4*)(lds + (AT_BUF - buf) + (srow + 64 * i) * AT_ROW + spart * 16) = st[i];
-            }
-            __syncthreads();
-        }
-        const float l = lsum + __shfl_xor(lsum, 32);
+        f32x16 sc0, sc1, sn0, sn1;
+        {
+            sc0 = zero16; sc1 = zero16;
+#pragma unroll
+            for (int d0 = 0; d0 < 4; ++d0) { const bf16x8 k0 = *(const LAS bf16x8*)(lds + koff + d0 * 32), k1 = *(const LAS bf16x8*)(lds + koff + 32 * AT_ROW + d0 * 32);
+                sc0 = MFMA32(k0, qf[d0], sc0); sc1 = MFMA32(k1, qf[d0], sc1); }
+        }
+        int ks_next = AT_SLOT, ks_fill = 2 * AT_SLOT;
+#define ATT_BODY(HAS_NEXT) do { \
+            const int vs = (t & 1) * AT_SLOT; \
+            if (HAS_NEXT) { const int tk = (t + 2 < NT) ? t + 2 : NT - 1; const bf16* kg = kg0 + (size_t)tk * 64 * DM; const bf16* vg = vg0 + (t + 1) * 64; \
+                stK[0] = *(const u32x4*)(kg); stK[1] = *(const u32x4*)(kg + 64); stV[0] = *(const u32x4*)(vg); stV[1] = *(const u32x4*)(vg + (size_t)64 * TOK); } \
+            bf16x8 pf[2][2]; \
+            {   \
+                bf16x8 kf[2][4]; \
+                if (HAS_NEXT) { _Pragma("unroll") for (int d0 = 0; d0 < 4; ++d0) { kf[0][d0] = *(const LAS bf16x8*)(lds + ks_next + koff + d0 * 32); kf[1][d0] = *(const LAS bf16x8*)(lds + ks_next + koff + 32 * AT_ROW + d0 * 32); } \
+                    sn0 = MFMA32(kf[0][0], qf[0], zero16); sn1 = MFMA32(kf[1][0], qf[0], zero16); \
+                    _Pragma("unroll") for (int d0 = 1; d0 < 4; ++d0) { sn0 = MFMA32(kf[0][d0], qf[d0], sn0); sn1 = MFMA32(kf[1][d0], qf[d0], sn1); } } \
+                _Pragma("unroll") for (int i = 0; i < 16; i += 2) { sc0[i] = __builtin_amdgcn_exp2f(sc0[i]); sc0[i + 1] = __builtin_amdgcn_exp2f(sc0[i + 1]); lsum0 += sc0[i]; lsum1 += sc0[i + 1]; } \
+                _Pragma("unroll") for (int sx = 0; sx < 2; ++sx) { u32x4 w; w.x = pk2(sc0[8 * sx], sc0[8 * sx + 1]); w.y = pk2(sc0[8 * sx + 2], sc0[8 * sx + 3]); w.z = pk2(sc0[8 * sx + 4], sc0[8 * sx + 5]); w.w = pk2(sc0[8 * sx + 6], sc0[8 * sx + 7]); pf[0][sx] = __builtin_bit_cast(bf16x8, w); } \
+                if (HAS_NEXT) { __builtin_amdgcn_sched_group_barrier(0x100, 4, 0); _Pragma("unroll") for (int q = 0; q < 4; ++q) { __builtin_amdgcn_sched_group_barrier(0x8, 1, 0); __builtin_amdgcn_sched_group_barrier(0x100, 1, 0); __builtin_amdgcn_sched_group_barrier(0x402, 5, 0); } _Pragma("unroll") for (int q = 0; q < 4; ++q) { __builtin_amdgcn_sched_group_barrier(0x8, 1, 0); __builtin_amdgcn_sched_group_barrier(0x402, 5, 0); } } \
+            } \
+            __builtin_amdgcn_sched_barrier(0); \
+            {   \
+                bf16x8 vf[4][2]; \
+                _Pragma("unroll") for (int sx = 0; sx < 2; ++sx) _Pragma("unroll") for (int dvb = 0; dvb < 4; ++dvb) vf[dvb][sx] = *(const LAS bf16x8*)(lds + vs + voff + dvb * 32 * AT_ROW + sx * 32); \
+                _Pragma("unroll") for (int sx = 0; sx < 2; ++sx) _Pragma("unroll") for (int dvb = 0; dvb < 4; ++dvb) o[dvb] = MFMA32(vf[dvb][sx], pf[0][sx], o[dvb]); \
+                _Pragma("unroll") for (int i = 0; i < 16; i += 2) { sc1[i] = __builtin_amdgcn_exp2f(sc1[i]); sc1[i + 1] = __builtin_amdgcn_exp2f(sc1[i + 1]); lsum0 += sc1[i]; lsum1 += sc1[i + 1]; } \
+                _Pragma("unroll") for (int sx = 0; sx < 2; ++sx) { u32x4 w; w.x = pk2(sc1[8 * sx], sc1[8 * sx + 1]); w.y = pk2(sc1[8 * sx + 2], sc1[8 * sx + 3]); w.z = pk2(sc1[8 * sx + 4], sc1[8 * sx + 5]); w.w = pk2(sc1[8 * sx + 6], sc1[8 * sx + 7]); pf[1][sx] = __builtin_bit_cast(bf16x8, w); } \
+                __builtin_amdgcn_sched_group_barrier(0x100, 4, 0); _Pragma("unroll") for (int q = 0; q < 4; ++q) { __builtin_amdgcn_sched_group_barrier(0x8, 1, 0); __builtin_amdgcn_sched_group_barrier(0x100, 1, 0); __builtin_amdgcn_sched_group_barrier(0x402, 5, 0); } _Pragma("unroll") for (int q = 0; q < 4; ++q) { __builtin_amdgcn_sched_group_barrier(0x8, 1, 0); __builtin_amdgcn_sched_group_barrier(0x402, 5, 0); } \
+            } \
+            __builtin_amdgcn_sched_barrier(0); \
+            {   \
+                bf16x8 vf[4][2]; \
+                _Pragma("unroll") for (int sx = 0; sx < 2; ++sx) _Pragma("unroll") for (int dvb = 0; dvb < 4; ++dvb) vf[dvb][sx] = *(const LAS bf16x8*)(lds + vs + voff + dvb * 32 * AT_ROW + 64 + sx * 32); \
+                _Pragma("unroll") for (int sx = 0; sx < 2; ++sx) _Pragma("unroll") for (int dvb = 0; dvb < 4; ++dvb) o[dvb] = MFMA32(vf[dvb][sx], pf[1][sx], o[dvb]); \
+                __builtin_amdgcn_sched_group_barrier(0x100, 4, 0); _Pragma("unroll") for (int q = 0; q < 4; ++q) { __builtin_amdgcn_sched_group_barrier(0x8, 1, 0); __builtin_amdgcn_sched_group_barrier(0x100, 1, 0); } __builtin_amdgcn_sched_group_barrier(0x8, 4, 0); \
+            } \
+            if (HAS_NEXT) { *(LAS u32x4*)(lds + ks_fill + sdst) = stK[0]; *(LAS u32x4*)(lds + ks_fill + 64 * AT_ROW + sdst) = stK[1]; \
+                *(LAS u32x4*)(lds + AT_V + (AT_SLOT - vs) + sdst) = stV[0]; *(LAS u32x4*)(lds + AT_V + (AT_SLOT - vs) + 64 * AT_ROW + sdst) = stV[1]; } \
+            __syncthreads(); \
+            if (HAS_NEXT) { sc0 = sn0; sc1 = sn1; const int tmp = ks_next; ks_next = ks_fill; ks_fill = (tmp == 0) ? 2 * AT_SLOT : tmp - AT_SLOT; } \
+        } while (0)
+        int t = 0;
+        for (; t < NT - 1; ++t) ATT_BODY(true);
+        ATT_BODY(false);
+#undef ATT_BODY
+        const float lsum = lsum0 + lsum1;
+        KArgs ka = KA(); const float lam = P_SCAL[0]; const float* sub_g = ka->in[19];
+        const float l = add_x32(lsum);
         LAS float* X = (LAS float*)(lds + AT_X);
         if (c == 1) { const float f = lam / l;
 #pragma unroll
@@ -495,7 +590,7 @@
             for (int dvb = 0; dvb < 4; ++dvb)
 #pragma unroll
                 for (int i = 0; i < 16; ++i) { const float v = o[dvb][i] * f - X[(qg * 128 + dvb * 32 + crow(i, h)) * 32 + r]; o[dvb][i] = v; ss += v * v; }
-            ss += __shfl_xor(ss, 32);
+            ss = add_x32(ss);
             const float rstd = rsqrtf(ss * (1.f / 128.f) + EPS) * out_scale;
 #pragma unroll
             for (int dvb = 0; dvb < 4; ++dvb)
@@ -516,142 +611,149 @@
     extern __shared__ __attribute__((aligned(16))) unsigned char lds_raw[];
     LAS unsigned char* lds = (LAS unsigned char*)lds_raw;
     cg::grid_group grid = cg::this_grid();
-    const int tid = threadIdx.x, lane = tid & 63, wave = __builtin_amdgcn_readfirstlane(tid >> 6);
     const int G = gridDim.x, bid = blockIdx.x;
+    const int wv = __builtin_amdgcn_readfirstlane(threadIdx.x >> 6);
     const int vcu = (G % 8 == 0) ? (bid % 8) * (G / 8) + bid / 8 : bid;
-    const int gw = vcu * 8 + wave, NGW = G * 8;
-    unsigned char* ws = args.ws;
-    const float* x_in = args.in[0]; const float* c_in = args.in[1]; const float* ctx_in = args.in[2]; const float* c_ctx = args.in[3];
-    const float* norm_g = args.in[4]; const float* w_mod = args.in[5]; const float* b_mod = args.in[6];
-
-    const float* w_qkv = args.in[11]; const float* w_o = args.in[12]; const float* q_g = args.in[13]; const float* k_g = args.in[14];
-    const float* lq1 = args.in[15]; const float* lk1 = args.in[16]; const float* lq2 = args.in[17]; const float* lk2 = args.in[18];
-    const float* sub_g = args.in[19]; const float* w_f = args.in[20];
-    float* out = args.out;
-    float* ada = (float*)(ws + WS_ADA); float* scal = (float*)(ws + WS_SCAL); f32x2* rope = (f32x2*)(ws + WS_ROPE);
-    bf16* WQKV = (bf16*)(ws + WS_WQKV); bf16* WO = (bf16*)(ws + WS_WO); bf16* WF = (bf16*)(ws + WS_WF);
-    bf16* DFTS = (bf16*)(ws + WS_DFTS); bf16* DFTC = (bf16*)(ws + WS_DFTC);
-    float* Y1 = (float*)(ws + WS_Y1); bf16* HB = (bf16*)(ws + WS_HB); bf16* BIG = (bf16*)(ws + WS_BIG);
+    const int NGW = G * 8;
     const int lo = args.ph_lo, hi = args.ph_hi;
     int ph = 0;
-    unsigned* barw = (unsigned*)ws;
     volatile LAS unsigned* bst = (volatile LAS unsigned*)(lds + LDS_BYTES - 64);
-    if (tid < 2) bst[tid] = 0u;
-    if (bid == 0) { for (int i = tid; i < XCD_BAR_WORDS; i += 512) __hip_atomic_store(barw + i, 0u, __ATOMIC_RELAXED, __HIP_MEMORY_SCOPE_AGENT); }
-    __syncthreads();
-    XcdBarrier xbar; xbar.bar = barw; xbar.x = 0; xbar.st = bst;
+    { KArgs ka = KA(); unsigned* barw = (unsigned*)P_WS; const int tid = wv * 64 + lane_id_v();
+      if (tid < 2) bst[tid] = 0u;
+      if (bid == 0) { for (int i = tid; i < XCD_BAR_WORDS; i += 512) __hip_atomic_store(barw + i, 0u, __ATOMIC_RELAXED, __HIP_MEMORY_SCOPE_AGENT); }
+      __syncthreads(); }
+    unsigned xcc = 0;
 #ifndef REP_MASK
 #define REP_MASK 0
 #endif
 #define NREP(k) (((REP_MASK >> (k)) & 1) ? 2 : 1)
 #define RUN() (lo <= ph && ph < hi)
-#define SEAM() do { if (lo <= ph && ph + 1 < hi) { if (ph == 0) { grid.sync(); xbar = xcd_barrier_post(barw, bst); } else { xcd_barrier(xbar); if ((REP_MASK >> 6) & 1) { xcd_barrier(xbar); } } } ++ph; } while (0)
+#define XBAR() do { KArgs kb = KA(); XcdBarrier xb_; xb_.bar = (unsigned*)kb->ws; xb_.x = xcc; xb_.st = bst; xcd_barrier(xb_, wv == 0 && lane_id_v() == 0); } while (0)
+#define SEAM() do { if (lo <= ph && ph + 1 < hi) { if (ph == 0) { grid.sync(); KArgs kb = KA(); xcc = xcd_barrier_post((unsigned*)kb->ws, bst, wv == 0 && lane_id_v() == 0).x; } else { XBAR(); if ((REP_MASK >> 6) & 1) { XBAR(); } } } ++ph; } while (0)
 
     if (RUN()) for (int rep = 0; rep < NREP(0); ++rep) {
         if (rep) grid.sync();
-        for (int r2 = 0; r2 < NREP(8); ++r2) ada_phase(lds, c_in, c_ctx, w_mod, b_mod, ada, G, bid);
+        KArgs ka = KA();
+        for (int r2 = 0; r2 < NREP(8); ++r2) ada_phase(lds, ka->in[1], ka->in[3], ka->in[5], ka->in[6], P_ADA, G, bid, wv);
+        const int tid = wv * 64 + lane_id_v();
+        const int lane = tid & 63, wave = wv, gw = vcu * 8 + wave;
         LAS float* scr = (LAS float*)(lds + wave * 16640);
         constexpr int I_GU = 16 * 88, I_D = 44 * 16, I_QKV = 16 * 48, I_O = 16 * 16;
         constexpr int NITEMS = 4 * I_GU + 4 * I_D + I_QKV + 2 * I_O;
         for (int r2 = 0; r2 < NREP(9); ++r2)
         for (int it = gw; it < NITEMS; it += NGW) {
             int q = it;
-            if (q < 4 * I_GU) { const int f = q / I_GU; transpose_item(((f & 1) ? args.in[9] : args.in[7]) + (size_t)(f >> 1) * DM * NGU, DM, NGU, (bf16*)(ws + WS_WGU + f * WGU_SZ), true, scr, q % I_GU, lane); continue; } q -= 4 * I_GU;
-            if (q < 4 * I_D) { const int f = q / I_D; transpose_item(((f & 1) ? args.in[10] : args.in[8]) + (size_t)(f >> 1) * DFF * DM, DFF, DM, (bf16*)(ws + WS_WD + f * WD_SZ), false, scr, q % I_D, lane); continue; } q -= 4 * I_D;
-            if (q < I_QKV) { transpose_item(w_qkv, DM, 3072, WQKV, false, scr, q, lane); continue; } q -= I_QKV;
-            if (q < I_O) { transpose_item(w_o, DM, DM, WO, false, scr, q, lane); continue; } q -= I_O;
-            transpose_item(w_f, DM, DM, WF, false, scr, q, lane);
+            if (q < 4 * I_GU) { const int f = q / I_GU; transpose_item(((f & 1) ? ka->in[9] : ka->in[7]) + (size_t)(f >> 1) * DM * NGU, DM, NGU, (bf16*)(P_WS + WS_WGU + f * WGU_SZ), true, scr, q % I_GU, lane); continue; } q -= 4 * I_GU;
+            if (q < 4 * I_D) { const int f = q / I_D; transpose_item(((f & 1) ? ka->in[10] : ka->in[8]) + (size_t)(f >> 1) * DFF * DM, DFF, DM, (bf16*)(P_WS + WS_WD + f * WD_SZ), false, scr, q % I_D, lane); continue; } q -= 4 * I_D;
+            if (q < I_QKV) { transpose_item(ka->in[11], DM, 3072, P_WQKV, false, scr, q, lane); continue; } q -= I_QKV;
+            if (q < I_O) { transpose_item(ka->in[12], DM, DM, P_WO, false, scr, q, lane); continue; } q -= I_O;
+            transpose_item(ka->in[20], DM, DM, P_WF, false, scr, q, lane);
         }
         const int gt = vcu * 512 + tid, NGT = G * 512;
         for (int r2 = 0; r2 < NREP(10); ++r2)
-        for (int i = gt; i < 2048 * 512; i += NGT) { const int k = i >> 9, j0 = (i & 511) * 8; const bool isS = j0 >= 2048; const int jj = j0 & 2047;
+        for (int i = gt; i < 2048 * 256; i += NGT) { const int k = i >> 8, j0 = (i & 255) * 8; const bool isS = j0 >= 1024; const int jj = j0 & 1023;
             float v[8];
 #pragma unroll
             for (int e = 0; e < 8; ++e) { const int idx = (k * (jj + e)) & 2047; float sn, cs; sincospif((float)idx * (1.0f / 1024.0f), &sn, &cs); v[e] = (isS ? -sn : cs) * 0.02209708691f; }
             u32x4 w; w.x = pk2(v[0], v[1]); w.y = pk2(v[2], v[3]); w.z = pk2(v[4], v[5]); w.w = pk2(v[6], v[7]);
-            *(u32x4*)(DFTS + (size_t)k * 4096 + j0) = w; }
+            *(u32x4*)(P_DFTS + (size_t)k * 2048 + j0) = w; }
         for (int i = gt; i < 512 * 32; i += NGT) { const int f = i >> 5, c0 = (i & 31) * 8; const bool isS = f >= 256; const int ff = f & 255;
             float v[8];
 #pragma unroll
             for (int e = 0; e < 8; ++e) { const int idx = (ff * (c0 + e)) & 255; float sn, cs; sincospif((float)idx * (1.0f / 128.0f), &sn, &cs); v[e] = (isS ? sn : cs) * 0.0625f; }
             u32x4 w; w.x = pk2(v[0], v[1]); w.y = pk2(v[2], v[3]); w.z = pk2(v[4], v[5]); w.w = pk2(v[6], v[7]);
-            *(u32x4*)(DFTC + (size_t)f * 256 + c0) = w; }
+            *(u32x4*)(P_DFTC + (size_t)f * 256 + c0) = w; }
         for (int i = gt; i < 2048 * 32; i += NGT) { const int pos = i >> 5, axis = (i >> 4) & 1, p = i & 15;
             const float inv_freq = powf(10000.0f, -((float)p / 16.0f)); const float ang = (float)(axis ? (pos & 63) : (pos >> 6)) * inv_freq;
-            float sn, cs; sincosf(ang, &sn, &cs); rope[i] = (f32x2){cs, sn}; }
+            float sn, cs; sincosf(ang, &sn, &cs); P_ROPE[i] = (f32x2){cs, sn}; }
         if (bid == 0 && wave == 0) {
-            float p1 = wave_sum(lq1[lane] * lk1[lane]), p2 = wave_sum(lq2[lane] * lk2[lane]);
-            float mq = fabsf(q_g[lane]), mk = fabsf(k_g[lane]);
+            float p1 = wave_sum(ka->in[15][lane] * ka->in[16][lane]), p2 = wave_sum(ka->in[17][lane] * ka->in[18][lane]);
+            float mq = fabsf(ka->in[13][lane]), mk = fabsf(ka->in[14][lane]);
 #pragma unroll
             for (int o = 1; o < 64; o <<= 1) { mq = fmaxf(mq, __shfl_xor(mq, o)); mk = fmaxf(mk, __shfl_xor(mk, o)); }
-            if (lane == 0) { scal[0] = expf(p1) - expf(p2) + 0.2f; scal[1] = 8.0f * mq * mk * 1.44269504089f; }
+            if (lane == 0) { P_SCAL[0] = expf(p1) - expf(p2) + 0.2f; P_SCAL[1] = 8.0f * mq * mk * 1.44269504089f; }
         }
     }
     SEAM();
 
     for (int fi = 0; fi < 4; ++fi) {
-        const int layer = fi >> 1, which = fi & 1;
-        const bool with_ctx = (fi == 0);
-        const float* adaL = ada + (size_t)layer * 17 * NMOD;
-        const float* xres = (fi == 0) ? x_in : out;
-        if (RUN()) for (int rep = 0; rep < NREP(1); ++rep) norm_phase(xres, ctx_in, norm_g + (size_t)(layer * 3 + which * 2) * DM, adaL, which * 6, HB, with_ctx, vcu, NGW);
+#define FI() int fi_ = fi; asm volatile("" : "+s"(fi_)); const int layer = fi_ >> 1, which = fi_ & 1; const bool with_ctx = (fi_ == 0); (void)layer; (void)which; (void)with_ctx
+        if (RUN()) for (int rep = 0; rep < NREP(1); ++rep) { KArgs ka = KA(); FI();
+            norm_phase((fi_ == 0) ? ka->in[0] : (const float*)P_OUT, ka->in[2], ka->in[4] + (size_t)(layer * 3 + which * 2) * DM, P_ADA + (size_t)layer * 17 * NMOD, which * 6, P_HB, with_ctx, vcu, NGW, wv); }
         SEAM();
         if (RUN()) for (int rep = 0; rep < NREP(2); ++rep) {
-            if (rep) xcd_barrier(xbar);
-            pg8::Gemm g{HB, (const bf16*)(ws + WS_WGU + fi * WGU_SZ), DM, DM, DM, 0u, 0u};
+            if (rep) XBAR();
+            KArgs ka = KA(); FI();
+            pg8::Gemm g{P_HB, (const bf16*)(P_WS + WS_WGU + fi_ * WGU_SZ), DM, DM, DM, 0u, 0u};
             pg8::Order S; S.init(with_ctx ? 144 : 128, 22, 1, with_ctx ? 0 : 1, 0, G, bid);
-            pg8::EpiSwiglu E{BIG};
-            pg8::gemm_phase<pg8::EpiSwiglu, pg8::Order>(lds, g, S, E);
+            pg8::EpiSwiglu E{P_BIG};
+            pg8::gemm_phase<pg8::EpiSwiglu, pg8::Order>(lds, g, S, E, wv);
         }
         SEAM();
-        if (RUN()) {
-            pg8::Gemm g{BIG, (const bf16*)(ws + WS_WD + fi * WD_SZ), DFF, DFF, DFF, 0u, 0u};
+        if (RUN()) { KArgs ka = KA(); FI();
+            pg8::Gemm g{P_BIG, (const bf16*)(P_WS + WS_WD + fi_ * WD_SZ), DFF, DFF, DFF, 0u, 0u};
             pg8::Order S; S.init(with_ctx ? 144 : 128, 4, 1, with_ctx ? 0 : 1, 0, G, bid);
-            pg8::EpiGateRes E{xres, ctx_in, out, Y1, adaL, which * 6 + 2, 0.5f};
-            pg8::gemm_phase<pg8::EpiGateRes, pg8::Order>(lds, g, S, E);
+            pg8::EpiGateRes E{fi_ == 0 ? 1 : 0, layer, which * 6 + 2, 0.5f};
+            pg8::gemm_phase<pg8::EpiGateRes, pg8::Order>(lds, g, S, E, wv);
         }
         SEAM();
-        if (which == 0) {
-            if (RUN()) for (int rep = 0; rep < NREP(7); ++rep) norm_phase(out, Y1, norm_g + (size_t)(layer * 3 + 1) * DM, adaL, 3, HB, layer == 0, vcu, NGW);
+        if ((fi & 1) == 0) {
+            if (RUN()) for (int rep = 0; rep < NREP(7); ++rep) { KArgs ka = KA(); FI();
+                if (layer == 0) norm_phase(P_OUT, P_Y1, ka->in[4] + (size_t)(layer * 3 + 1) * DM, P_ADA + (size_t)layer * 17 * NMOD, 3, P_HB, true, vcu, NGW, wv);
+                else norm_fourier_phase(P_OUT, ka->in[4] + (size_t)(layer * 3 + 1) * DM, P_ADA + (size_t)layer * 17 * NMOD, P_HB, (float*)(P_WS + WS_H1024), vcu, NGW, wv); }
             SEAM();
-            if (layer == 0) {
+            if (fi == 0) {
                 if (RUN()) for (int rep = 0; rep < NREP(5); ++rep) {
-                    if (rep) xcd_barrier(xbar);
-                    for (int v = 0; v < 2; ++v) {
-                        pg8::Gemm g; pg8::Order S; pg8::EpiBf16Split E;
-                        if (v == 0) { g = pg8::Gemm{HB, WQKV, DM, DM, DM, 0u, 0u}; S.init(144, 8, 1, 0, 0, G, bid); E = pg8::EpiBf16Split{BIG, DM, DM, QK_STRIDE}; }
-                        else { g = pg8::Gemm{WQKV + (size_t)2048 * DM, HB, DM, DM, DM, 0u, 0u}; S.init(4, 144, 1, 0, 0, G, bid); E = pg8::EpiBf16Split{BIG + 2 * QK_STRIDE, TOK, TOK, (size_t)1024 * TOK}; }
-                        pg8::gemm_phase<pg8::EpiBf16Split, pg8::Order>(lds, g, S, E);
+                    if (rep) XBAR();
+                    { KArgs ka = KA();
+                        pg8::Gemm g{P_HB, P_WQKV, DM, DM, DM, 0u, 0u}; pg8::Order S; S.init(144, 8, 1, 0, 0, G, bid); pg8::EpiBf16Split E{P_BIG, DM, DM, QK_STRIDE};
+                        pg8::gemm_phase<pg8::EpiBf16Split, pg8::Order>(lds, g, S, E, wv); }
+                    { KArgs ka = KA();
+                        pg8::Gemm g{P_WQKV + (size_t)2048 * DM, P_HB, DM, DM, DM, 0u, 0u}; pg8::Order S; S.init(4, 144, 1, 0, 0, G, bid); pg8::EpiBf16Split E{P_BIG + 2 * QK_STRIDE, TOK, TOK, (size_t)1024 * TOK};
+                        pg8::gemm_phase<pg8::EpiBf16Split, pg8::Order>(lds, g, S, E, wv); }
+                }
+                SEAM();
+                if (RUN()) { KArgs ka = KA(); qknorm_phase(P_BIG, P_BIG + QK_STRIDE, ka->in[13], ka->in[14], P_ROPE, vcu, NGW, wv); }
+                SEAM();
+                if (RUN()) for (int rep = 0; rep < NREP(3); ++rep) { KArgs ka = KA();
+                    attn_phase(lds, P_BIG, P_BIG + QK_STRIDE, P_BIG + 2 * QK_STRIDE, P_HB, 0.8f, G, bid, wv); }
+                SEAM();
+            } else {
+                if (RUN()) for (int rep = 0; rep < NREP(4); ++rep) {
+                    if (rep) XBAR();
+                    KArgs ka = KA();
+                    pg8::Gemm g{P_DFTC, P_HB, 256, 256, DM, 0u, 512u};
+                    pg8::Order S; S.init(1, 128, 4, 0, 1, G, bid); S.chan = 1;
+                    pg8::EpiChan E{P_BIG};
+                    pg8::gemm_phase<pg8::EpiChan, pg8::Order>(lds, g, S, E, wv);
+                    {   KArgs ka = KA();
+                        const int tid = wv * 64 + lane_id_v();
+                        const int i = vcu * 512 + tid;
+                        if (i < NB * 1024) { const int b = i >> 10, chn = i & 1023, gq = chn >> 8, m = chn & 255;
+                            const f32x4* hp = (const f32x4*)((const float*)(P_WS + WS_H1024) + (size_t)b * DM + gq * 256); const u32x2* cp = (const u32x2*)(P_DFTC + (size_t)m * 256);
+                            float sum = 0.f;
+#pragma unroll 4
+                            for (int c4 = 0; c4 < 64; ++c4) { const f32x4 hv = hp[c4]; const u32x2 cw = cp[c4];
+                                sum += hv.x * bf_lo(cw.x) + hv.y * bf_hi(cw.x) + hv.z * bf_lo(cw.y) + hv.w * bf_hi(cw.y); }
+                            ((float*)(P_WS + WS_T))[i] = sum * 0.02209708691f; }
                     }
                 }
                 SEAM();
-                if (RUN()) qknorm_phase(BIG, BIG + QK_STRIDE, q_g, k_g, rope, vcu, NGW);
-                SEAM();
-                if (RUN()) for (int rep = 0; rep < NREP(3); ++rep) attn_phase(lds, BIG, BIG + QK_STRIDE, BIG + 2 * QK_STRIDE, HB, sub_g, scal[0], scal[1], 0.8f, G, bid);
-                SEAM();
-            } else {
                 if (RUN()) for (int rep = 0; rep < NREP(4); ++rep) {
-                    if (rep) xcd_barrier(xbar);
-                    pg8::Gemm g{DFTC, HB, 256, 256, DM, 0u, 512u};
-                    pg8::Order S; S.init(2, 128, 4, 0, 1, G, bid);
-                    pg8::EpiChan E{BIG};
-                    pg8::gemm_phase<pg8::EpiChan, pg8::Order>(lds, g, S, E);
-                }
-                SEAM();
-                if (RUN()) for (int rep = 0; rep < NREP(4); ++rep) {
-                    if (rep) xcd_barrier(xbar);
-                    pg8::Gemm g{DFTS, BIG, 4096, 4096, 4096, 0u, 0u};
+                    if (rep) XBAR();
+                    KArgs ka = KA();
+                    pg8::Gemm g{P_DFTS, P_BIG, 2048, 2048, 2048, 0u, 0u};
                     pg8::Order S; S.init(8, 64, 1, 0, 0, G, bid);
-                    pg8::EpiBf16Split E{HB + (size_t)CTX * DM, DM, DM, (size_t)TOK * DM};
-                    pg8::gemm_phase<pg8::EpiBf16Split, pg8::Order>(lds, g, S, E);
+                    pg8::EpiSeq E{P_HB + (size_t)CTX * DM, (const float*)(P_WS + WS_T)};
+                    pg8::gemm_phase<pg8::EpiSeq, pg8::Order>(lds, g, S, E, wv);
                 }
                 SEAM();
             }
-            if (RUN()) {
-                pg8::Gemm g{HB, layer == 0 ? WO : WF, DM, DM, DM, 0u, 0u};
+            if (RUN()) { KArgs ka = KA(); FI();
+                pg8::Gemm g{P_HB, layer == 0 ? P_WO : P_WF, DM, DM, DM, 0u, 0u};
                 pg8::Order S; S.init(128, 4, 1, 1, 0, G, bid);
-                pg8::EpiGateRes E{out, ctx_in, out, Y1, adaL, 5, 1.0f};
-                pg8::gemm_phase<pg8::EpiGateRes, pg8::Order>(lds, g, S, E);
+                pg8::EpiGateRes E{0, layer, 5, 1.0f};
+                pg8::gemm_phase<pg8::EpiGateRes, pg8::Order>(lds, g, S, E, wv);
             }
             SEAM();
         }
```

Result: faster. 3.852 ms (-4.1%).
